# Optimization experiments

Hardware: AMD Instinct MI355X
Metric: run time of the kernel (lower is better)

Reference implementation:

```python
"""Hybrid bidirectional backbone layer for a diffusion / flow-matching generator over latent tokens.

Each layer: adaLN-modulated RMSNorm -> ONE combined input projection whose columns are partitioned
among two parallel token mixers (HGRN2 gated linear recurrence with state expansion, scanned in
raster order; GLA gated linear attention with a low-rank data-dependent decay, scanned in
column-major order), both bidirectional and chunkwise, each widened Mamba-style with a SiLU gate
path; each branch is projected to D_MODEL, merged by per-channel sigmoid gates from the input,
then one output projection and a gated residual add. Context tokens form an un-noised prefix of
the same trunk: they are modulated by c_ctx, read only context, and every latent scan starts from
its direction's final context state. A final RMSNorm closes the trunk.

Inputs: x (BATCH, SEQ, D_MODEL), c (BATCH, D_MODEL), ctx (BATCH, CTX_LEN, D_MODEL), c_ctx (D_MODEL,)
plus per-layer parameters. Output: (BATCH, SEQ, D_MODEL) latent stream.
"""
import jax, jax.numpy as jnp
from jax import lax
import numpy as np

D_MODEL = 2048
BATCH = 2
SEQ = 8192
DEPTH = 1

GRID_W = 64
CTX_LEN = 256
CHUNK = 64
EPS = 1e-6
A_HEADS = 16
A_DK = 128
A_DV = 128
A_KW = A_HEADS * A_DK
A_VW = A_HEADS * A_DV
B_HEADS = 4
B_DK = 256
B_DV = 512
B_KW = B_HEADS * B_DK
B_VW = B_HEADS * B_DV
B_RANK = 16
GATE_NORMALIZER = 16.0
IN_COLS = (A_KW, A_VW, A_KW, A_KW, A_VW, B_KW, B_KW, B_VW, B_RANK, B_RANK, B_VW, D_MODEL, D_MODEL)
N_IN = sum(IN_COLS)


def rms_norm(x, g):
    xf = x.astype(jnp.float32)
    y = xf * lax.rsqrt(jnp.mean(xf * xf, axis=-1, keepdims=True) + EPS)
    return (y * g.astype(jnp.float32)).astype(x.dtype)


def heads(t, n_heads):
    b, l, w = t.shape
    return t.reshape(b, l, n_heads, w // n_heads).transpose(0, 2, 1, 3)


def unheads(t):
    b, h, l, d = t.shape
    return t.transpose(0, 2, 1, 3).reshape(b, l, h * d)


def to_colmajor(t):
    b, l, w = t.shape
    rows = l // GRID_W
    return t.reshape(b, rows, GRID_W, w).transpose(0, 2, 1, 3).reshape(b, l, w)


def from_colmajor(t):
    b, l, w = t.shape
    rows = l // GRID_W
    return t.reshape(b, GRID_W, rows, w).transpose(0, 2, 1, 3).reshape(b, l, w)


def identity(t):
    return t


def chunked_gated_scan(q, k, v, log_f, s0):
    """S_t = diag(exp(log_f_t)) S_{t-1} + k_t v_t^T ; o_t = S_t^T q_t, chunkwise over CHUNK tokens.
    q, k, log_f: (B, H, L, dk); v: (B, H, L, dv); s0: (B, H, dk, dv). Returns o (B, H, L, dv), S_L."""
    out_dtype = v.dtype
    b, h, l, dk = q.shape
    dv = v.shape[-1]
    n = l // CHUNK

    def chunks(t):
        return jnp.moveaxis(t.astype(jnp.float32).reshape(b, h, n, CHUNK, t.shape[-1]), 2, 0)

    incl = jnp.tril(jnp.ones((CHUNK, CHUNK), dtype=bool))[:, :, None]

    def step(state, inp):
        qc, kc, vc, lfc = inp
        cum = jnp.cumsum(lfc, axis=-2)
        o_inter = jnp.einsum('bhcd,bhde->bhce', qc * jnp.exp(cum), state)
        rel = cum[:, :, :, None, :] - cum[:, :, None, :, :]
        decay = jnp.exp(jnp.where(incl, rel, -jnp.inf))
        scores = jnp.einsum('bhid,bhjd,bhijd->bhij', qc, kc, decay)
        o_intra = jnp.einsum('bhij,bhje->bhie', scores, vc)
        last = cum[:, :, -1:, :]
        k_to_end = kc * jnp.exp(last - cum)
        new_state = jnp.exp(last[:, :, 0, :])[..., None] * state + jnp.einsum('bhcd,bhce->bhde', k_to_end, vc)
        return new_state, o_inter + o_intra

    s_final, o = lax.scan(step, s0.astype(jnp.float32), (chunks(q), chunks(k), chunks(v), chunks(log_f)))
    o = jnp.moveaxis(o, 0, 2).reshape(b, h, l, dv)
    return o.astype(out_dtype), s_final


def bidirectional_scan(q, k_fwd, k_bwd, v, lf_fwd, lf_bwd, s0_fwd, s0_bwd):
    o_f, s_f = chunked_gated_scan(q, k_fwd, v, lf_fwd, s0_fwd)
    o_b, s_b = chunked_gated_scan(jnp.flip(q, 2), jnp.flip(k_bwd, 2), jnp.flip(v, 2), jnp.flip(lf_bwd, 2), s0_bwd)
    return o_f + jnp.flip(o_b, 2), s_f, s_b


def group_rms_gate(o, n_heads, g, gate):
    b, l, w = o.shape
    of = o.astype(jnp.float32).reshape(b, l, n_heads, w // n_heads)
    of = of * lax.rsqrt(jnp.mean(of * of, axis=-1, keepdims=True) + EPS)
    return (of.reshape(b, l, w) * g.astype(jnp.float32)).astype(gate.dtype) * jax.nn.silu(gate)


def hybrid_mixer(h, w_in, lb, gk_w, gk_b, a_norm_g, b_norm_g, w_pa, w_pb, w_out, states, latent, with_output):
    split_at = [int(s) for s in np.cumsum(IN_COLS)[:-1]]
    (a_q, a_i, a_ff, a_fb, a_g, b_q, b_k, b_v, b_rf, b_rb, b_g, m_a, m_b) = jnp.split(
        jnp.einsum('bld,dn->bln', h, w_in), split_at, axis=-1)
    s_af0, s_ab0, s_bf0, s_bb0 = states

    lb = lb.astype(jnp.float32)
    f_f = lb[:A_KW] + (1.0 - lb[:A_KW]) * jax.nn.sigmoid(a_ff.astype(jnp.float32))
    f_b = lb[A_KW:] + (1.0 - lb[A_KW:]) * jax.nn.sigmoid(a_fb.astype(jnp.float32))
    o_a, s_af, s_ab = bidirectional_scan(
        heads(a_q, A_HEADS), heads(1.0 - f_f, A_HEADS), heads(1.0 - f_b, A_HEADS), heads(a_i, A_HEADS),
        heads(jnp.log(f_f), A_HEADS), heads(jnp.log(f_b), A_HEADS), s_af0, s_ab0)

    order, unorder = (to_colmajor, from_colmajor) if latent else (identity, identity)
    lf_bf = jax.nn.log_sigmoid(jnp.einsum('blr,rk->blk', b_rf, gk_w[0]).astype(jnp.float32)
                               + gk_b[0].astype(jnp.float32)) / GATE_NORMALIZER
    lf_bb = jax.nn.log_sigmoid(jnp.einsum('blr,rk->blk', b_rb, gk_w[1]).astype(jnp.float32)
                               + gk_b[1].astype(jnp.float32)) / GATE_NORMALIZER
    kb = heads(order(b_k), B_HEADS)
    o_b, s_bf, s_bb = bidirectional_scan(
        heads(order(b_q), B_HEADS) * (B_DK ** -0.5), kb, kb, heads(order(b_v), B_HEADS),
        heads(order(lf_bf), B_HEADS), heads(order(lf_bb), B_HEADS), s_bf0, s_bb0)
    new_states = (s_af, s_ab, s_bf, s_bb)
    if not with_output:
        return None, new_states

    o_a = group_rms_gate(unheads(o_a), A_HEADS, a_norm_g, a_g)
    o_b = group_rms_gate(unorder(unheads(o_b)), B_HEADS, b_norm_g, b_g)
    y = (jax.nn.sigmoid(m_a) * jnp.einsum('blv,vd->bld', o_a, w_pa)
         + jax.nn.sigmoid(m_b) * jnp.einsum('blv,vd->bld', o_b, w_pb))
    return jnp.einsum('bld,de->ble', y, w_out), new_states


def setup_inputs(seed: int = 0) -> dict:
    key = jax.random.key(seed)
    ks = jax.random.split(key, 20)
    f32 = jnp.float32
    nrm = lambda k, shape, s: jax.random.normal(k, shape, f32) * s
    return {
        'x': nrm(ks[0], (BATCH, SEQ, D_MODEL), 1.0),
        'c': nrm(ks[1], (BATCH, D_MODEL), 1.0),
        'ctx': nrm(ks[2], (BATCH, CTX_LEN, D_MODEL), 1.0),
        'c_ctx': nrm(ks[3], (D_MODEL,), 1.0),
        'w_ada': nrm(ks[4], (DEPTH, D_MODEL, 3 * D_MODEL), 0.5 * D_MODEL ** -0.5),
        'b_ada': nrm(ks[5], (DEPTH, 3 * D_MODEL), 0.01),
        'norm_g': 1.0 + nrm(ks[6], (DEPTH, D_MODEL), 0.1),
        'w_in': nrm(ks[7], (DEPTH, D_MODEL, N_IN), D_MODEL ** -0.5),
        'hgrn_lb_logits': nrm(ks[8], (DEPTH + 1, 2 * A_KW), 0.5),
        'gla_w_gk': nrm(ks[9], (DEPTH, 2, B_RANK, B_KW), B_RANK ** -0.5),
        'gla_b_gk': nrm(ks[10], (DEPTH, 2, B_KW), 0.1),
        'hgrn_onorm_g': 1.0 + nrm(ks[11], (DEPTH, A_VW), 0.1),
        'gla_onorm_g': 1.0 + nrm(ks[12], (DEPTH, B_VW), 0.1),
        'w_pa': nrm(ks[13], (DEPTH, A_VW, D_MODEL), A_VW ** -0.5),
        'w_pb': nrm(ks[14], (DEPTH, B_VW, D_MODEL), B_VW ** -0.5),
        'w_out': nrm(ks[15], (DEPTH, D_MODEL, D_MODEL), D_MODEL ** -0.5),
        'final_norm_g': 1.0 + nrm(ks[16], (D_MODEL,), 0.1),
    }


def reference(x, c, ctx, c_ctx, w_ada, b_ada, norm_g, w_in, hgrn_lb_logits, gla_w_gk, gla_b_gk,
              hgrn_onorm_g, gla_onorm_g, w_pa, w_pb, w_out, final_norm_g):
    b = x.shape[0]
    lower_bounds = jnp.cumsum(jax.nn.softmax(hgrn_lb_logits.astype(jnp.float32), axis=0), axis=0)
    for l in range(DEPTH):
        shift, scale, gate = jnp.split(jnp.einsum('bd,de->be', jax.nn.silu(c), w_ada[l]) + b_ada[l], 3, axis=-1)
        shift_c, scale_c, gate_c = jnp.split(jnp.einsum('d,de->e', jax.nn.silu(c_ctx), w_ada[l]) + b_ada[l], 3, axis=-1)
        params = (w_in[l], lower_bounds[l], gla_w_gk[l], gla_b_gk[l], hgrn_onorm_g[l], gla_onorm_g[l],
                  w_pa[l], w_pb[l], w_out[l])
        zero_states = (jnp.zeros((b, A_HEADS, A_DK, A_DV), jnp.float32), jnp.zeros((b, A_HEADS, A_DK, A_DV), jnp.float32),
                       jnp.zeros((b, B_HEADS, B_DK, B_DV), jnp.float32), jnp.zeros((b, B_HEADS, B_DK, B_DV), jnp.float32))
        last = l == DEPTH - 1
        h_ctx = rms_norm(ctx, norm_g[l]) * (1.0 + scale_c) + shift_c
        y_ctx, ctx_states = hybrid_mixer(h_ctx, *params, zero_states, latent=False, with_output=not last)
        h_x = rms_norm(x, norm_g[l]) * (1.0 + scale[:, None, :]) + shift[:, None, :]
        y_x, _ = hybrid_mixer(h_x, *params, ctx_states, latent=True, with_output=True)
        x = x + gate[:, None, :] * y_x
        if not last:
            ctx = ctx + gate_c * y_ctx
    return rms_norm(x, final_norm_g)
```

## Files before the change

### kernel.hip

```cpp
#include <hip/hip_runtime.h>
#include <cstdio>
#include <cstdint>

#define LAS __attribute__((address_space(3)))
typedef unsigned short u16;
typedef short bf16x8 __attribute__((ext_vector_type(8)));
typedef float f32x2 __attribute__((ext_vector_type(2)));
typedef float f32x4 __attribute__((ext_vector_type(4)));
typedef float f32x16 __attribute__((ext_vector_type(16)));
typedef unsigned u32x2 __attribute__((ext_vector_type(2)));
typedef unsigned u32x4 __attribute__((ext_vector_type(4)));
typedef __bf16 bf16x2_t __attribute__((ext_vector_type(2)));
typedef _Float16 f16x2_t __attribute__((ext_vector_type(2)));

constexpr int D = 2048, NB = 2, SEQ = 8192, LCTX = 256;
constexpr int M_LAT = NB * SEQ;
constexpr int M_ALL = M_LAT + NB * LCTX;
constexpr int N_IN = 20512;
constexpr int NCHUNK = M_ALL / 32;
constexpr float EPS = 1e-6f;
constexpr int NSCAN_ROWS = 12544;
constexpr int NGATE_ROWS = 8192;

constexpr size_t WS_PDONE = 1024;
constexpr size_t WS_BAR = 4096;
constexpr size_t WS_FLG = WS_BAR + 16384;
constexpr size_t WS_MOD = WS_FLG + 64 * 256 * 4 * 4;
constexpr size_t WS_SSO = WS_MOD + 3 * 6144 * 4;
constexpr size_t WS_SSA = WS_SSO + (size_t)M_LAT * 32 * 4;
constexpr size_t WS_SSB = WS_SSA + (size_t)M_LAT * 64 * 4;
constexpr size_t WS_WTG = WS_SSB + (size_t)M_LAT * 64 * 4;
constexpr size_t WS_H   = WS_WTG + (size_t)NGATE_ROWS * D * 2;
constexpr size_t WS_WTS = WS_H + (size_t)M_ALL * D * 2;
constexpr size_t WS_LFB = WS_WTS;
constexpr size_t WS_R   = WS_LFB + (size_t)2 * NCHUNK * 1024 * 32 * 2;
constexpr size_t WS_AQ  = WS_R + (size_t)NCHUNK * 32 * 32 * 4;
constexpr size_t WS_AV  = WS_AQ + (size_t)NCHUNK * 2048 * 32 * 2;
constexpr size_t WS_ALF = WS_AV + (size_t)NCHUNK * 2048 * 32 * 2;
constexpr size_t WS_BQ  = WS_ALF + (size_t)2 * NCHUNK * 2048 * 32 * 2;
constexpr size_t WS_BK  = WS_BQ + (size_t)NCHUNK * 1024 * 32 * 2;
constexpr size_t WS_BV  = WS_BK + (size_t)NCHUNK * 1024 * 32 * 2;
constexpr size_t WS_MGA = WS_BV + (size_t)NCHUNK * 2048 * 32 * 2;
constexpr size_t WS_END = WS_MGA + (size_t)M_LAT * 2048 * 2;
constexpr size_t WS_MGB = WS_AQ;
constexpr size_t WS_Y   = WS_ALF;
constexpr size_t WS_WTP = WS_ALF + (size_t)M_LAT * 2048 * 2;
static_assert(WS_WTS + (size_t)NSCAN_ROWS * D * 2 <= WS_R, "LFB overlay");
static_assert(WS_MGB + (size_t)M_LAT * 2048 * 2 <= WS_AV, "MGB overlay");
static_assert(WS_WTP + (size_t)3 * D * D * 2 <= WS_BQ, "WTP overlay");
static_assert(WS_END <= (size_t)672137216, "workspace");

constexpr int LDS_BYTES = 155648;

struct Params {
    const float *x, *c, *ctx, *c_ctx, *w_ada, *b_ada, *norm_g, *w_in, *lb_logits, *gk_w, *gk_b, *onorm_a, *onorm_b, *w_pa, *w_pb, *w_out, *final_g;
    float* out; unsigned char* ws;
    int ph_lo, ph_hi;
};

__device__ __forceinline__ unsigned pk_bf16(float lo, float hi) { f32x2 v = {lo, hi}; return __builtin_bit_cast(unsigned, __builtin_convertvector(v, bf16x2_t)); }
__device__ __forceinline__ unsigned pk_f16(float lo, float hi) { f32x2 v = {lo, hi}; return __builtin_bit_cast(unsigned, __builtin_convertvector(v, f16x2_t)); }
__device__ __forceinline__ float bf_lo(unsigned w) { return __uint_as_float(w << 16); }
__device__ __forceinline__ float bf_hi(unsigned w) { return __uint_as_float(w & 0xffff0000u); }
__device__ __forceinline__ float bf_sel(unsigned w, int hi) { return hi ? bf_hi(w) : bf_lo(w); }
__device__ __forceinline__ float h_sel(unsigned w, int hi) { return (float)__builtin_bit_cast(_Float16, (u16)(hi ? (w >> 16) : (w & 0xffffu))); }
__device__ __forceinline__ float sigmoidf_(float v) { return __builtin_amdgcn_rcpf(1.0f + __builtin_amdgcn_exp2f(v * -1.4426950408889634f)); }
__device__ __forceinline__ float wave_sum(float v) {
#pragma unroll
    for (int o = 1; o < 64; o <<= 1) v += __shfl_xor(v, o);
    return v;
}
#define LDS_WAIT() asm volatile("s_waitcnt lgkmcnt(0)" ::: "memory")
#define VM_WAIT() asm volatile("s_waitcnt vmcnt(0)" ::: "memory")

namespace pg8 {
constexpr int BM = 256, BK = 64, HALF = 128, HTB = HALF * BK * 2, STAGE_BYTES = 8 * HTB, KD = 2048, NT = KD / BK;
__device__ __forceinline__ int lds_byte(int r, int c) { const int st = (r >> 4) * 2 + (c >> 5), rr = r & 15, cc = c & 31, ob = rr * 64 + cc * 2; return st * 1024 + (ob ^ (((ob >> 9) & 1) << 5)); }
__device__ __forceinline__ void stage_rc(int b, int& R, int& C) { const int st = b / 1024, sb = b % 1024, swz = sb ^ (((sb >> 9) & 1) << 5); R = (st >> 1) * 16 + swz / 64; C = (st & 1) * 32 + (swz % 64) / 2; }
__device__ __forceinline__ int perm32(int rho) { const int n = rho >> 4, i = rho & 15; return 8 * (i >> 2) + 4 * n + (i & 3); }

struct Unit { const char* A; const char* B; unsigned mode; unsigned hstepA; unsigned kstepA; int pm, pn; };
__device__ __forceinline__ unsigned voffA_of(unsigned mode, int R, int C) {
    if (mode == 0u) return (unsigned)(R * KD + C) * 2u;
    if (mode == 1u) return (unsigned)(R * 64 * KD + C) * 2u;
    if (mode == 2u) return (unsigned)((((R >> 5) * 64 + (C >> 5)) * 1024) + (R & 31) * 32 + (C & 31)) * 2u;
    return (unsigned)((((R & 63) * 4 * 64 + (C >> 5)) * 1024) + (R >> 6) * 32 + (C & 31)) * 2u;
}

template <class Epi, class Sched, bool TRANS, bool PERM_A, bool PERM_B>
__device__ __forceinline__ void gemm_phase(LAS unsigned char* lds, const Sched& S, const Epi& E) {
    const int tid = threadIdx.x, wid = __builtin_amdgcn_readfirstlane(tid >> 6), lane = tid & 63, wr = wid >> 2, wc = wid & 3, fr = lane & 15, fq = lane >> 4;
    int RaA[2], CA[2]; unsigned voffB[2];
#pragma unroll
    for (int i = 0; i < 2; ++i) { int R, C; stage_rc(tid * 16 + i * 8192, R, C);
        RaA[i] = PERM_A ? ((R & ~31) + perm32(R & 31)) : R; CA[i] = C; const int Rb = PERM_B ? ((R & ~31) + perm32(R & 31)) : R;
        voffB[i] = (unsigned)(Rb * KD + C) * 2u; }
    constexpr size_t kstep = (size_t)(BK * 2);
    constexpr size_t hstepB = (size_t)HALF * KD * 2;
    const unsigned ldsw = (unsigned)wid * 1024u;
    const int aoff = lds_byte(wr * 64 + fr, fq * 8), boff = lds_byte(wc * 32 + fr, fq * 8);
#define PG8_SA(b, h) (((b) * 2 + (h)) * HTB)
#define PG8_SB(b, h) ((4 + (b) * 2 + (h)) * HTB)
#define PG8_STAGE(bufoff, gbase, voff) do { _Pragma("unroll") for (int _i = 0; _i < 2; ++_i) \
        __builtin_amdgcn_global_load_lds((const unsigned*)((const char*)(gbase) + (voff)[_i]), (LAS unsigned*)(lds + (bufoff) + ldsw + _i * 8192), 16, 0, 0); } while (0)
#define PG8_LDA(dst, b, h) do { _Pragma("unroll") for (int m = 0; m < 4; ++m) _Pragma("unroll") for (int k = 0; k < 2; ++k) dst[m][k] = *(const LAS bf16x8*)(lds + PG8_SA(b, h) + aoff + m * 2048 + k * 1024); } while (0)
#define PG8_LDB(dst, b, h) do { _Pragma("unroll") for (int n = 0; n < 2; ++n) _Pragma("unroll") for (int k = 0; k < 2; ++k) dst[n][k] = *(const LAS bf16x8*)(lds + PG8_SB(b, h) + boff + n * 2048 + k * 1024); } while (0)
#define PG8_MMA(ai, bj, At, Bt) do { __builtin_amdgcn_s_setprio(1); _Pragma("unroll") for (int m = 0; m < 4; ++m) _Pragma("unroll") for (int n = 0; n < 2; ++n) _Pragma("unroll") for (int k = 0; k < 2; ++k) \
        acc[ai][bj][m][n] = TRANS ? __builtin_amdgcn_mfma_f32_16x16x32_bf16(Bt[n][k], At[m][k], acc[ai][bj][m][n], 0, 0, 0) \
                                  : __builtin_amdgcn_mfma_f32_16x16x32_bf16(At[m][k], Bt[n][k], acc[ai][bj][m][n], 0, 0, 0); __builtin_amdgcn_s_setprio(0); } while (0)
#define PG8_WAIT_V(n) asm volatile("s_waitcnt vmcnt(" #n ")" ::: "memory")
#define PG8_WAIT_L(n) asm volatile("s_waitcnt lgkmcnt(" #n ")" ::: "memory")
#define PG8_BAR __builtin_amdgcn_s_barrier()
#define PG8_SCHED __builtin_amdgcn_sched_barrier(0)
    Unit cur, nxt; int ui = 0;
    if (!S.next(0, cur)) return;
    f32x4 acc[2][2][4][2];
#pragma unroll
    for (int a = 0; a < 2; ++a)
#pragma unroll
        for (int b = 0; b < 2; ++b)
#pragma unroll
            for (int m = 0; m < 4; ++m)
#pragma unroll
                for (int n = 0; n < 2; ++n) acc[a][b][m][n] = (f32x4){0.f, 0.f, 0.f, 0.f};
    bf16x8 At[4][2], B0[2][2], B1[2][2];
    const char* cA = cur.A; const char* cB = cur.B;
    unsigned vA[2] = {voffA_of(cur.mode, RaA[0], CA[0]), voffA_of(cur.mode, RaA[1], CA[1])};
    size_t hA = cur.hstepA, kA = cur.kstepA;
    PG8_STAGE(PG8_SB(0, 0), cB, voffB); PG8_STAGE(PG8_SA(0, 0), cA, vA); PG8_STAGE(PG8_SB(0, 1), cB + hstepB, voffB); PG8_STAGE(PG8_SA(0, 1), cA + hA, vA);
    if (wr == 1) PG8_BAR;
    PG8_WAIT_V(4); PG8_BAR;
    PG8_STAGE(PG8_SB(1, 0), cB + kstep, voffB); PG8_STAGE(PG8_SA(1, 0), cA + kA, vA); PG8_STAGE(PG8_SB(1, 1), cB + hstepB + kstep, voffB);
    PG8_WAIT_V(6); PG8_BAR;
    for (;;) {
        const bool has_next = S.next(ui + 1, nxt);
        const char* nA = has_next ? nxt.A : cA; const char* nB = has_next ? nxt.B : cB;
        unsigned vN[2]; size_t hN, kN;
        if (has_next) { vN[0] = voffA_of(nxt.mode, RaA[0], CA[0]); vN[1] = voffA_of(nxt.mode, RaA[1], CA[1]); hN = nxt.hstepA; kN = nxt.kstepA; } else { vN[0] = vA[0]; vN[1] = vA[1]; hN = hA; kN = kA; }
        for (int t = 0; t < NT; t += 2) {
            const bool last = (t == NT - 2);
            const char* a1 = cA + (size_t)(t + 1) * kA;
            const char* a2 = last ? nA : cA + (size_t)(t + 2) * kA; const char* b2 = last ? nB : cB + (size_t)(t + 2) * kstep;
            const char* a3 = a2 + (last ? kN : kA); const char* b3 = b2 + kstep;
            unsigned v2[2] = {last ? vN[0] : vA[0], last ? vN[1] : vA[1]}; const size_t h2 = last ? hN : hA;
            PG8_LDB(B0, 0, 0); PG8_SCHED; PG8_LDA(At, 0, 0); PG8_STAGE(PG8_SA(1, 1), a1 + hA, vA);
            PG8_WAIT_L(8); PG8_BAR; PG8_WAIT_L(0); PG8_MMA(0, 0, At, B0); PG8_BAR; PG8_SCHED;
            PG8_LDB(B1, 0, 1); PG8_STAGE(PG8_SB(0, 0), b2, voffB);
            PG8_BAR; PG8_WAIT_L(0); PG8_MMA(0, 1, At, B1); PG8_BAR;
            PG8_LDA(At, 0, 1); PG8_STAGE(PG8_SA(0, 0), a2, v2);
            PG8_BAR; PG8_WAIT_L(0); PG8_MMA(1, 0, At, B0); PG8_BAR; PG8_SCHED;
            PG8_STAGE(PG8_SB(0, 1), b2 + hstepB, voffB);
            PG8_WAIT_V(6); PG8_BAR; PG8_MMA(1, 1, At, B1); PG8_BAR;
            PG8_LDB(B0, 1, 0); PG8_SCHED; PG8_LDA(At, 1, 0); PG8_STAGE(PG8_SA(0, 1), a2 + h2, v2);
            PG8_WAIT_L(8); PG8_BAR; PG8_WAIT_L(0); PG8_MMA(0, 0, At, B0); PG8_BAR; PG8_SCHED;
            PG8_LDB(B1, 1, 1); PG8_STAGE(PG8_SB(1, 0), b3, voffB);
            PG8_BAR; PG8_WAIT_L(0); PG8_MMA(0, 1, At, B1); PG8_BAR;
            PG8_LDA(At, 1, 1); PG8_STAGE(PG8_SA(1, 0), a3, v2);
            PG8_BAR; PG8_WAIT_L(0); PG8_MMA(1, 0, At, B0); PG8_BAR; PG8_SCHED;
            PG8_STAGE(PG8_SB(1, 1), b3 + hstepB, voffB);
            PG8_WAIT_V(6); PG8_BAR; PG8_MMA(1, 1, At, B1); PG8_BAR;
        }
        E(acc, cur, wr, wc, fr, fq);
        if (!has_next) break;
#pragma unroll
        for (int a = 0; a < 2; ++a)
#pragma unroll
            for (int b = 0; b < 2; ++b)
#pragma unroll
                for (int m = 0; m < 4; ++m)
#pragma unroll
                    for (int n = 0; n < 2; ++n) acc[a][b][m][n] = (f32x4){0.f, 0.f, 0.f, 0.f};
        cur = nxt; cA = nA; cB = nB; vA[0] = vN[0]; vA[1] = vN[1]; hA = hN; kA = kN; ++ui;
    }
    PG8_WAIT_V(0);
    if (wr == 0) PG8_BAR;
    PG8_BAR;
#undef PG8_SA
#undef PG8_SB
#undef PG8_STAGE
#undef PG8_LDA
#undef PG8_LDB
#undef PG8_MMA
#undef PG8_WAIT_V
#undef PG8_WAIT_L
#undef PG8_BAR
#undef PG8_SCHED
}
}

typedef f32x4 AccT[2][2][4][2];

struct SchedScan {
    int G, c; const char* h; const char* wts;
    __device__ __forceinline__ bool next(int i, pg8::Unit& u) const {
        const int L = i * G + c;
        if (L >= 64 * 49 + 2 * 37) return false;
        int pm, pn;
        if (L < 64 * 49) { pm = L & 63; pn = L >> 6; }
        else { const int r = L - 64 * 49; pm = 64 + (r & 1); int q = r >> 1; pn = (q < 24) ? 8 + q : 36 + (q - 24); }
        u.pm = pm; u.pn = pn; u.B = wts + (size_t)pn * 256 * 4096;
        if (pn >= 32 && pm < 64) {
            const int b = pm >> 5, pp = pm & 31;
            u.A = h + (size_t)(b * 8192 + 2 * pp) * 4096; u.mode = 1u; u.hstepA = 4096u; u.kstepA = 128u;
        } else { u.A = h + (size_t)pm * 256 * 4096; u.mode = 0u; u.hstepA = 128u * 4096u; u.kstepA = 128u; }
        return true;
    }
};
struct SchedStd {
    int G, c, nN; const char* A; const char* B; unsigned mode;
    __device__ __forceinline__ bool next(int i, pg8::Unit& u) const {
        const int L = i * G + c;
        if (L >= 64 * nN) return false;
        u.pm = L & 63; u.pn = L >> 6; u.B = B + (size_t)u.pn * 256 * 4096; u.mode = mode;
        if (mode == 0u) { u.A = A + (size_t)u.pm * 256 * 4096; u.hstepA = 128u * 4096u; u.kstepA = 128u; }
        else if (mode == 2u) { u.A = A + (size_t)u.pm * 8 * 64 * 2048; u.hstepA = 4u * 64u * 2048u; u.kstepA = 4096u; }
        else { const int bb = u.pm >> 5, pp = u.pm & 31;
            u.A = A + ((size_t)(bb * 256 + (pp >> 3)) * 64 * 1024 + (size_t)(4 * (pp & 7)) * 32) * 2; u.hstepA = 2u * 32u * 2u; u.kstepA = 4096u; }
        return true;
    }
};

struct EpiScan {
    unsigned char* ws; const float* lbl;
    __device__ __forceinline__ void operator()(const AccT& acc, const pg8::Unit& u, int wr, int wc, int fr, int fq) const {
        const int pn = u.pn;
        int kind, pl, W; size_t base;
        if (pn < 8) { kind = 0; pl = pn; W = 2048; base = WS_AQ; }
        else if (pn < 16) { kind = 0; pl = pn - 8; W = 2048; base = WS_AV; }
        else if (pn < 24) { kind = 1; pl = pn - 16; W = 2048; base = WS_ALF; }
        else if (pn < 32) { kind = 2; pl = pn - 24; W = 2048; base = WS_ALF + (size_t)NCHUNK * 2048 * 32 * 2; }
        else if (pn < 36) { kind = 3; pl = pn - 32; W = 1024; base = WS_BQ; }
        else if (pn < 40) { kind = 0; pl = pn - 36; W = 1024; base = WS_BK; }
        else if (pn < 48) { kind = 0; pl = pn - 40; W = 2048; base = WS_BV; }
        else { kind = 4; pl = 0; W = 32; base = WS_R; }
#pragma unroll
        for (int bj = 0; bj < 2; ++bj)
#pragma unroll
            for (int n = 0; n < 2; ++n) {
                const int ch = pl * 256 + bj * 128 + wc * 32 + n * 16 + fr;
                float lb = 0.f;
                if (kind == 1 || kind == 2) { const int li = (kind == 2 ? 2048 : 0) + ch; lb = sigmoidf_(lbl[li] - lbl[4096 + li]); }
#pragma unroll
                for (int ai = 0; ai < 2; ++ai)
#pragma unroll
                    for (int q = 0; q < 2; ++q) {
                        const int chunk = u.pm * 8 + ai * 4 + wr * 2 + q;
                        f32x4 v0 = acc[ai][bj][2 * q][n], v1 = acc[ai][bj][2 * q + 1][n];
                        if (kind == 4) {
                            if (wc == 0 && bj == 0) { float* dst = (float*)(ws + base) + ((size_t)chunk * 32 + (n * 16 + fr)) * 32 + 8 * fq; *(f32x4*)dst = v0; *(f32x4*)(dst + 4) = v1; }
                        } else {
                            u32x4 w;
                            if (kind == 1 || kind == 2) {
                                float t[8] = {v0[0], v0[1], v0[2], v0[3], v1[0], v1[1], v1[2], v1[3]};
#pragma unroll
                                for (int e = 0; e < 8; ++e) t[e] = __log2f(lb + (1.0f - lb) * sigmoidf_(t[e]));
                                w.x = pk_f16(t[0], t[1]); w.y = pk_f16(t[2], t[3]); w.z = pk_f16(t[4], t[5]); w.w = pk_f16(t[6], t[7]);
                            } else {
                                if (kind == 3) { v0 = v0 * 0.0625f; v1 = v1 * 0.0625f; }
                                w.x = pk_bf16(v0[0], v0[1]); w.y = pk_bf16(v0[2], v0[3]); w.z = pk_bf16(v1[0], v1[1]); w.w = pk_bf16(v1[2], v1[3]);
                            }
                            const int chs = (pn >= 32 && pn < 40) ? ((ch & ~255) | ((ch & 1) << 7) | ((ch & 255) >> 1)) : ch;
                            u16* dst = (u16*)(ws + base) + (((size_t)chunk * 4 + fq) * W + chs) * 8;
                            *(u32x4*)dst = w;
                        }
                    }
            }
    }
};

struct EpiGate {
    unsigned char* ws; u16* OA; u16* OB; const float* gain_a; const float* gain_b; const unsigned* pdone;
    __device__ __forceinline__ void operator()(const AccT& acc, const pg8::Unit& u, int wr, int wc, int fr, int fq) const {
        const int pn = u.pn;
        const int row0 = u.pm * 256 + wr * 64 + fr;
        if (pn < 8 || pn >= 24) {
            unsigned spins = 0;
            while (__hip_atomic_load(pdone + u.pm * 4, __ATOMIC_RELAXED, __HIP_MEMORY_SCOPE_AGENT) < 64u) { __builtin_amdgcn_s_sleep(8); if (++spins > (1u << 22)) break; }
            __builtin_amdgcn_fence(__ATOMIC_ACQUIRE, "agent");
        }
        if (pn >= 16) {
            u16* MG = (u16*)(ws + (pn < 24 ? WS_MGA : WS_MGB));
            const int col0 = ((pn - 16) & 7) * 256 + wc * 32 + 8 * fq;
#pragma unroll
            for (int ai = 0; ai < 2; ++ai)
#pragma unroll
                for (int m = 0; m < 4; ++m) { u16* rowp = MG + (size_t)(row0 + ai * 128 + m * 16) * 2048 + col0;
#pragma unroll
                    for (int bj = 0; bj < 2; ++bj) { const f32x4 v0 = acc[ai][bj][m][0], v1 = acc[ai][bj][m][1]; u32x4 w;
                        w.x = pk_bf16(sigmoidf_(v0[0]), sigmoidf_(v0[1])); w.y = pk_bf16(sigmoidf_(v0[2]), sigmoidf_(v0[3]));
                        w.z = pk_bf16(sigmoidf_(v1[0]), sigmoidf_(v1[1])); w.w = pk_bf16(sigmoidf_(v1[2]), sigmoidf_(v1[3]));
                        *(u32x4*)(rowp + bj * 128) = w; } }
        } else {
            const bool isA = pn < 8; const int pl = isA ? pn : pn - 8;
            u16* O = isA ? OA : OB; const float* gain = isA ? gain_a : gain_b;
            const float* SS = (const float*)(ws + (isA ? WS_SSA : WS_SSB));
            const int col0 = pl * 256 + wc * 32 + 8 * fq;
            f32x4 g[2][2];
#pragma unroll
            for (int bj = 0; bj < 2; ++bj) { g[bj][0] = *(const f32x4*)(gain + col0 + bj * 128); g[bj][1] = *(const f32x4*)(gain + col0 + bj * 128 + 4); }
#pragma unroll
            for (int ai = 0; ai < 2; ++ai)
#pragma unroll
                for (int m = 0; m < 4; ++m) {
                    const int row = row0 + ai * 128 + m * 16;
                    float rstd[2];
                    if (isA) {
#pragma unroll
                        for (int bj = 0; bj < 2; ++bj) { const f32x4 s = *(const f32x4*)(SS + (size_t)row * 64 + (pl * 2 + bj) * 4); rstd[bj] = rsqrtf(((s[0] + s[1]) + (s[2] + s[3])) * (1.0f / 128.0f) + EPS); }
                    } else {
                        const float* sp = SS + (size_t)row * 64 + (pl >> 1) * 16; float t = 0.f;
#pragma unroll
                        for (int k = 0; k < 4; ++k) { const f32x4 s = *(const f32x4*)(sp + 4 * k); t += (s[0] + s[1]) + (s[2] + s[3]); }
                        rstd[0] = rstd[1] = rsqrtf(t * (1.0f / 512.0f) + EPS);
                    }
                    size_t tb;
                    if (isA) tb = ((size_t)(row >> 5) * 64) * 1024 + (size_t)(row & 31) * 32;
                    else { const int bb = row >> 13, t = row & 8191, ps = (t & 63) * 128 + (t >> 6); tb = ((size_t)(bb * 256 + (ps >> 5)) * 64) * 1024 + (size_t)(ps & 31) * 32; }
                    u16* rowp = O + tb + (size_t)(col0 >> 5) * 1024 + (col0 & 31);
#pragma unroll
                    for (int bj = 0; bj < 2; ++bj) {
                        const u32x4 ov = *(const u32x4*)(rowp + bj * 4 * 1024);
                        const f32x4 a0 = acc[ai][bj][m][0], a1 = acc[ai][bj][m][1];
                        float o[8] = {bf_lo(ov.x), bf_hi(ov.x), bf_lo(ov.y), bf_hi(ov.y), bf_lo(ov.z), bf_hi(ov.z), bf_lo(ov.w), bf_hi(ov.w)};
                        float gt[8] = {a0[0], a0[1], a0[2], a0[3], a1[0], a1[1], a1[2], a1[3]};
                        float gg[8] = {g[bj][0][0], g[bj][0][1], g[bj][0][2], g[bj][0][3], g[bj][1][0], g[bj][1][1], g[bj][1][2], g[bj][1][3]};
#pragma unroll
                        for (int e = 0; e < 8; ++e) o[e] = (o[e] * rstd[bj] * gg[e]) * (gt[e] * sigmoidf_(gt[e]));
                        u32x4 w; w.x = pk_bf16(o[0], o[1]); w.y = pk_bf16(o[2], o[3]); w.z = pk_bf16(o[4], o[5]); w.w = pk_bf16(o[6], o[7]);
                        *(u32x4*)(rowp + bj * 4 * 1024) = w;
                    }
                }
        }
    }
};
constexpr int NAG_SCAN = 8;
constexpr int NH_SHARED = 7;
struct SchedHelp {
    int id; int n_first; const char* A; const char* B;
    __device__ __forceinline__ bool next(int i, pg8::Unit& u) const {
        int pm, tile;
        if (i < n_first) { const int L = i * 128 + id; pm = L & 63; tile = 16 + (L >> 6); }
        else { int L;
            if (id < 128) { if (i - n_first >= NH_SHARED) return false; L = (i - n_first) * 128 + id; }
            else { L = 128 * NH_SHARED + i * 64 + (id - 128); if (L >= 1024) return false; }
            const int r = L >> 6, q = L & 63, ti = q >> 2, bb = q & 1, side = (q >> 1) & 1;
            pm = bb * 32 + (side ? 16 + r : 15 - r); tile = ti < 8 ? ti : 24 + (ti - 8); }
        u.pm = pm; u.pn = tile; u.A = A + (size_t)pm * 256 * 4096; u.B = B + (size_t)tile * 256 * 4096; u.mode = 0u; u.hstepA = 128u * 4096u; u.kstepA = 128u;
        return true;
    }
};
struct SchedTiles {
    int G, c, tile0, nT; const char* A; const char* B;
    __device__ __forceinline__ bool next(int i, pg8::Unit& u) const {
        const int L = i * G + c;
        if (L >= 64 * nT) return false;
        u.pm = L & 63; u.pn = tile0 + (L >> 6); u.A = A + (size_t)u.pm * 256 * 4096; u.B = B + (size_t)u.pn * 256 * 4096; u.mode = 0u; u.hstepA = 128u * 4096u; u.kstepA = 128u;
        return true;
    }
};

template <int SECOND> struct EpiY {
    unsigned char* ws;
    __device__ __forceinline__ void operator()(const AccT& acc, const pg8::Unit& u, int wr, int wc, int fr, int fq) const {
        const u16* MG = (const u16*)(ws + (SECOND ? WS_MGB : WS_MGA)); u16* Y = (u16*)(ws + WS_Y);
        const int row0 = u.pm * 256 + wr * 64 + fr, col0 = u.pn * 256 + wc * 32 + 8 * fq;
#pragma unroll
        for (int ai = 0; ai < 2; ++ai)
#pragma unroll
            for (int m = 0; m < 4; ++m) { const int row = row0 + ai * 128 + m * 16;
#pragma unroll
                for (int bj = 0; bj < 2; ++bj) {
                    const u32x4 mv = *(const u32x4*)(MG + (size_t)row * 2048 + col0 + bj * 128);
                    const f32x4 a0 = acc[ai][bj][m][0], a1 = acc[ai][bj][m][1];
                    float o[8] = {a0[0] * bf_lo(mv.x), a0[1] * bf_hi(mv.x), a0[2] * bf_lo(mv.y), a0[3] * bf_hi(mv.y), a1[0] * bf_lo(mv.z), a1[1] * bf_hi(mv.z), a1[2] * bf_lo(mv.w), a1[3] * bf_hi(mv.w)};
                    u16* yp = Y + (size_t)row * 2048 + col0 + bj * 128;
                    if (SECOND) { const u32x4 yv = *(const u32x4*)yp;
                        o[0] += bf_lo(yv.x); o[1] += bf_hi(yv.x); o[2] += bf_lo(yv.y); o[3] += bf_hi(yv.y); o[4] += bf_lo(yv.z); o[5] += bf_hi(yv.z); o[6] += bf_lo(yv.w); o[7] += bf_hi(yv.w); }
                    u32x4 w; w.x = pk_bf16(o[0], o[1]); w.y = pk_bf16(o[2], o[3]); w.z = pk_bf16(o[4], o[5]); w.w = pk_bf16(o[6], o[7]);
                    *(u32x4*)yp = w;
                } }
    }
};

struct SchedY {
    int G, c; const char* OA; const char* OB; const char* WP;
    __device__ __forceinline__ bool next(int i, pg8::Unit& u) const {
        const int L = (i >> 1) * G + c;
        if (L >= 512) return false;
        const int pm = L & 63, pn = L >> 6; u.pm = pm; u.kstepA = 4096u;
        if ((i & 1) == 0) { u.pn = pn | 0x100; u.mode = 2u; u.A = OA + (size_t)pm * 8 * 64 * 2048; u.hstepA = 4u * 64u * 2048u; u.B = WP + (size_t)pn * 256 * 4096; }
        else { u.pn = pn; u.mode = 3u; const int bb = pm >> 5, pp = pm & 31;
            u.A = OB + ((size_t)(bb * 256 + (pp >> 3)) * 64 * 1024 + (size_t)(4 * (pp & 7)) * 32) * 2; u.hstepA = 2u * 32u * 2u; u.B = WP + (size_t)2048 * 4096 + (size_t)pn * 256 * 4096; }
        return true;
    }
};
struct EpiY2 {
    unsigned char* ws;
    __device__ __forceinline__ void operator()(const AccT& acc, const pg8::Unit& u, int wr, int wc, int fr, int fq) const {
        pg8::Unit v = u; v.pn = u.pn & 0xff;
        if (u.pn & 0x100) { EpiY<0> e{ws}; e(acc, v, wr, wc, fr, fq); } else { EpiY<1> e{ws}; e(acc, v, wr, wc, fr, fq); }
    }
};

struct EpiOut {
    const float* x; float* out; const float* mod; float* sso;
    __device__ __forceinline__ void operator()(const AccT& acc, const pg8::Unit& u, int wr, int wc, int fr, int fq) const {
        const int row0 = u.pm * 256 + wr * 64 + fr, col0 = u.pn * 256 + wc * 32 + 4 * fq;
        const float* gate = mod + (size_t)(u.pm >> 5) * 6144 + 4096;
        f32x4 gv[2][2];
#pragma unroll
        for (int bj = 0; bj < 2; ++bj)
#pragma unroll
            for (int n = 0; n < 2; ++n) gv[bj][n] = *(const f32x4*)(gate + col0 + bj * 128 + n * 16);
#pragma unroll
        for (int ai = 0; ai < 2; ++ai)
#pragma unroll
            for (int mh = 0; mh < 2; ++mh) {
                f32x4 xv[2][2][2];
#pragma unroll
                for (int mm = 0; mm < 2; ++mm) { const size_t off = (size_t)(row0 + ai * 128 + (2 * mh + mm) * 16) * 2048 + col0;
#pragma unroll
                    for (int bj = 0; bj < 2; ++bj)
#pragma unroll
                        for (int n = 0; n < 2; ++n) xv[mm][bj][n] = *(const f32x4*)(x + off + bj * 128 + n * 16); }
#pragma unroll
                for (int mm = 0; mm < 2; ++mm) { const int m = 2 * mh + mm; const int row = row0 + ai * 128 + m * 16; const size_t off = (size_t)row * 2048 + col0; float s = 0.f;
#pragma unroll
                    for (int bj = 0; bj < 2; ++bj)
#pragma unroll
                        for (int n = 0; n < 2; ++n) { const f32x4 o = xv[mm][bj][n] + gv[bj][n] * acc[ai][bj][m][n];
                            *(f32x4*)(out + off + bj * 128 + n * 16) = o; s += (o[0] * o[0] + o[1] * o[1]) + (o[2] * o[2] + o[3] * o[3]); }
                    s += __shfl_xor(s, 16); s += __shfl_xor(s, 32);
                    if (fq == 0) sso[(size_t)row * 32 + u.pn * 4 + wc] = s; }
            }
    }
};

__device__ __forceinline__ void transpose_item(const float* W, int N, int n0, int k0, u16* WTrow0, LAS float* scr, int lane) {
    float tv[32];
#pragma unroll
    for (int i = 0; i < 32; ++i) tv[i] = W[(size_t)(k0 + 2 * i + (lane >> 5)) * N + n0 + (lane & 31)];
#pragma unroll
    for (int i = 0; i < 32; ++i) scr[(2 * i + (lane >> 5)) * 33 + (lane & 31)] = tv[i];
    LDS_WAIT(); asm volatile("" ::: "memory");
    const int c = lane & 7;
#pragma unroll
    for (int j = 0; j < 4; ++j) { const int n = (lane >> 3) + 8 * j; const LAS float* s = scr + (8 * c) * 33 + n;
        u32x4 o; o.x = pk_bf16(s[0 * 33], s[1 * 33]); o.y = pk_bf16(s[2 * 33], s[3 * 33]); o.z = pk_bf16(s[4 * 33], s[5 * 33]); o.w = pk_bf16(s[6 * 33], s[7 * 33]);
        *(u32x4*)(WTrow0 + (size_t)n * 2048 + k0 + 8 * c) = o; }
    LDS_WAIT(); asm volatile("" ::: "memory");
}

__device__ __forceinline__ void phase0(const Params& p, LAS unsigned char* lds) {
    const int tid = threadIdx.x, wid = tid >> 6, lane = tid & 63;
    unsigned char* ws = p.ws;
    if (blockIdx.x < 192) {
        LAS float* sl = (LAS float*)lds;
        LAS float* red = (LAS float*)lds + 6144;
        for (int i = tid; i < 3 * 2048; i += 512) { const int v = i >> 11, d = i & 2047; const float cv = (v < 2) ? p.c[v * 2048 + d] : p.c_ctx[d]; sl[i] = cv * sigmoidf_(cv); }
        __syncthreads();
        const int cg4 = tid & 7, kl = tid >> 3;
        const int col = blockIdx.x * 32 + cg4 * 4;
        f32x4 a0 = {0, 0, 0, 0}, a1 = {0, 0, 0, 0}, a2 = {0, 0, 0, 0};
#pragma unroll 8
        for (int k = kl; k < 2048; k += 64) { const f32x4 w = *(const f32x4*)(p.w_ada + (size_t)k * 6144 + col); a0 += sl[k] * w; a1 += sl[2048 + k] * w; a2 += sl[4096 + k] * w; }
        LAS float* rp = red + tid * 12;
#pragma unroll
        for (int e = 0; e < 4; ++e) { rp[e] = a0[e]; rp[4 + e] = a1[e]; rp[8 + e] = a2[e]; }
        __syncthreads();
        if (tid < 96) { const int v = tid >> 5, cc = tid & 31, g4 = cc >> 2, e = cc & 3; float s = 0.f;
            for (int k = 0; k < 64; ++k) s += red[(k * 8 + g4) * 12 + v * 4 + e];
            ((float*)(ws + WS_MOD))[v * 6144 + blockIdx.x * 32 + cc] = s + p.b_ada[blockIdx.x * 32 + cc]; }
        __syncthreads();
    }
    LAS float* scr = (LAS float*)(lds + 65536 + wid * 8448);
    const int gw = blockIdx.x * 8 + wid, NGW = gridDim.x * 8;
    constexpr int I_IN = 32 * 641;
    u16* WTS = (u16*)(ws + WS_WTS); u16* WTG = (u16*)(ws + WS_WTG);
    for (int it = gw; it < I_IN; it += NGW) {
        const int kb = it / 641, cb = it - kb * 641, n0 = cb * 32;
        u16* dst;
        if (n0 < 8192) dst = WTS + (size_t)n0 * 2048;
        else if (n0 < 10240) dst = WTG + (size_t)(n0 - 8192) * 2048;
        else if (n0 < 14336) dst = WTS + (size_t)(8192 + n0 - 10240) * 2048;
        else if (n0 == 14336) dst = WTS + (size_t)12288 * 2048;
        else if (n0 < 16416) dst = WTG + (size_t)(2048 + n0 - 14368) * 2048;
        else dst = WTG + (size_t)(4096 + n0 - 16416) * 2048;
        transpose_item(p.w_in, N_IN, n0, kb * 64, dst, scr, lane);
    }
    { u32x4* z = (u32x4*)(WTS + (size_t)12320 * 2048); const int nz = 224 * 2048 * 2 / 16;
      for (int i = blockIdx.x * 512 + tid; i < nz; i += gridDim.x * 512) z[i] = (u32x4){0u, 0u, 0u, 0u}; }
}

__device__ __forceinline__ void phase_wtp(const Params& p, LAS unsigned char* lds, int part, int nparts) {
    const int tid = threadIdx.x, wid = tid >> 6, lane = tid & 63;
    LAS float* scr = (LAS float*)(lds + wid * 8448);
    const int gw = part * 8 + wid, NGW = nparts * 8;
    u16* WTP = (u16*)(p.ws + WS_WTP);
    for (int it = gw; it < 3 * 2048; it += NGW) {
        const int which = it >> 11, r = it & 2047;
        const float* W = which == 0 ? p.w_pa : (which == 1 ? p.w_pb : p.w_out);
        const int kb = r >> 6, cb = r & 63;
        transpose_item(W, 2048, cb * 32, kb * 64, WTP + (size_t)which * 2048 * 2048 + (size_t)(cb * 32) * 2048, scr, lane);
    }
    __syncthreads();
}

__device__ __forceinline__ void phase1(const Params& p) {
    const int tid = threadIdx.x, wid = tid >> 6, lane = tid & 63;
    const float* mod = (const float*)(p.ws + WS_MOD);
    u16* H = (u16*)(p.ws + WS_H);
    for (int i = blockIdx.x * 512 + tid; i < 64 * 256 * 4; i += gridDim.x * 512) ((unsigned*)(p.ws + WS_FLG))[i] = 0u;
    if (blockIdx.x == 0 && tid < 64) ((unsigned*)(p.ws + WS_PDONE))[tid * 4] = 0u;
    if (blockIdx.x == 0 && tid == 64) *(unsigned*)(p.ws + 256) = 0u;
    for (int m0 = 2 * (blockIdx.x * 8 + wid); m0 < M_ALL; m0 += 2 * gridDim.x * 8) {
        f32x4 xv[2][8]; float ss[2] = {0.f, 0.f};
#pragma unroll
        for (int rr = 0; rr < 2; ++rr) { const int m = m0 + rr;
            const float* src = (m < M_LAT) ? p.x + (size_t)m * D : p.ctx + (size_t)(m - M_LAT) * D;
            const f32x4* s4 = (const f32x4*)src + lane;
#pragma unroll
            for (int j = 0; j < 8; ++j) xv[rr][j] = s4[64 * j]; }
#pragma unroll
        for (int rr = 0; rr < 2; ++rr)
#pragma unroll
            for (int j = 0; j < 8; ++j) ss[rr] += (xv[rr][j][0] * xv[rr][j][0] + xv[rr][j][1] * xv[rr][j][1]) + (xv[rr][j][2] * xv[rr][j][2] + xv[rr][j][3] * xv[rr][j][3]);
#pragma unroll
        for (int rr = 0; rr < 2; ++rr) { const int m = m0 + rr;
            const int v = (m < M_LAT) ? (m >> 13) : 2;
            const float rstd = rsqrtf(wave_sum(ss[rr]) * (1.0f / D) + EPS);
            u32x2* o8 = (u32x2*)(H + (size_t)m * D) + lane;
#pragma unroll
            for (int j = 0; j < 8; ++j) { const int col = 4 * (lane + 64 * j);
                const f32x4 g = *(const f32x4*)(p.norm_g + col), sh = *(const f32x4*)(mod + v * 6144 + col), sc = *(const f32x4*)(mod + v * 6144 + 2048 + col);
                const f32x4 y = (xv[rr][j] * rstd * g) * (sc + 1.0f) + sh;
                o8[64 * j] = (u32x2){pk_bf16(y[0], y[1]), pk_bf16(y[2], y[3])}; } }
    }
}

__device__ __forceinline__ void phase2b(const Params& p, LAS unsigned char* lds) {
    const int tid = threadIdx.x;
    const float* R = (const float*)(p.ws + WS_R);
    u16* LFB = (u16*)(p.ws + WS_LFB);
    LAS float* rs = (LAS float*)lds;
    float w[2][2][16], bias[2][2];
#pragma unroll
    for (int d = 0; d < 2; ++d)
#pragma unroll
        for (int cc = 0; cc < 2; ++cc) { bias[d][cc] = p.gk_b[d * 1024 + cc * 512 + tid];
#pragma unroll
            for (int r = 0; r < 16; ++r) w[d][cc][r] = p.gk_w[(size_t)(d * 16 + r) * 1024 + cc * 512 + tid]; }
    int buf = 0;
    for (int chunk = blockIdx.x; chunk < NCHUNK; chunk += gridDim.x, buf ^= 1) {
        LAS float* rb = rs + buf * 1024;
        { const f32x2 v = *(const f32x2*)(R + (size_t)chunk * 1024 + 2 * tid); *(LAS f32x2*)(rb + 2 * tid) = v; }
        __syncthreads();
#pragma unroll
        for (int d = 0; d < 2; ++d)
        {
            float run[2] = {0.f, 0.f};
#pragma unroll 1
            for (int t8i = 0; t8i < 4; ++t8i) {
                const int t8 = d ? 3 - t8i : t8i;
                float z[2][8];
#pragma unroll
                for (int cc = 0; cc < 2; ++cc)
#pragma unroll
                    for (int e = 0; e < 8; ++e) z[cc][e] = bias[d][cc];
#pragma unroll
                for (int r = 0; r < 16; ++r) {
                    LAS float* ra = rb + (d * 16 + r) * 32 + t8 * 8; asm volatile("" : "+v"(ra));
                    const f32x4 r0 = *(const LAS f32x4*)ra, r1 = *(const LAS f32x4*)(ra + 4);
#pragma unroll
                    for (int cc = 0; cc < 2; ++cc) { const float ww = w[d][cc][r];
#pragma unroll
                        for (int e = 0; e < 4; ++e) { z[cc][e] = __builtin_fmaf(r0[e], ww, z[cc][e]); z[cc][4 + e] = __builtin_fmaf(r1[e], ww, z[cc][4 + e]); } }
                }
#pragma unroll
                for (int cc = 0; cc < 2; ++cc) {
                    float zz[8];
#pragma unroll
                    for (int e = 0; e < 8; ++e) zz[e] = z[cc][e];
#pragma unroll
                    for (int e = 0; e < 8; ++e) { const float a = fabsf(zz[e]); zz[e] = (fminf(zz[e], 0.f) - __logf(1.0f + __expf(-a))) * (0.0625f * 1.4426950408889634f); }
#pragma unroll
                    for (int e_ = 0; e_ < 8; ++e_) { const int e = d ? 7 - e_ : e_; run[cc] += zz[e]; zz[e] = run[cc]; }
                    u32x4 o; o.x = pk_f16(zz[0], zz[1]); o.y = pk_f16(zz[2], zz[3]); o.z = pk_f16(zz[4], zz[5]); o.w = pk_f16(zz[6], zz[7]);
                    const int ch = cc * 512 + tid, chs = (ch & ~255) | ((ch & 1) << 7) | ((ch & 255) >> 1);
                    *(u32x4*)(LFB + ((((size_t)d * NCHUNK + chunk) * 4 + t8) * 1024 + chs) * 8) = o;
                }
            }
        }
    }
    __syncthreads();
}

__device__ __forceinline__ bf16x8 pack8(const f32x16& x, int s) {
    u32x4 pk; pk.x = pk_bf16(x[8 * s + 0], x[8 * s + 1]); pk.y = pk_bf16(x[8 * s + 2], x[8 * s + 3]); pk.z = pk_bf16(x[8 * s + 4], x[8 * s + 5]); pk.w = pk_bf16(x[8 * s + 6], x[8 * s + 7]);
    return __builtin_bit_cast(bf16x8, pk);
}
__device__ __forceinline__ unsigned rot16(unsigned x) { return (x >> 16) | (x << 16); }
template <int NW> __device__ __forceinline__ void maybe_rev(unsigned (&w)[NW], bool rev) {
    unsigned r[NW];
#pragma unroll
    for (int k = 0; k < NW; ++k) r[k] = rot16(w[NW - 1 - k]);
#pragma unroll
    for (int k = 0; k < NW; ++k) w[k] = rev ? r[k] : w[k];
}
__device__ __forceinline__ void ld16(unsigned (&w)[8], const u16* p) { const u32x4 a = *(const u32x4*)p, b = *(const u32x4*)(p + 8); w[0] = a.x; w[1] = a.y; w[2] = a.z; w[3] = a.w; w[4] = b.x; w[5] = b.y; w[6] = b.z; w[7] = b.w; }
__device__ __forceinline__ void ld16q(unsigned (&w)[8], const u16* p, size_t qstride) { const u32x4 a = *(const u32x4*)p, b = *(const u32x4*)(p + qstride); w[0] = a.x; w[1] = a.y; w[2] = a.z; w[3] = a.w; w[4] = b.x; w[5] = b.y; w[6] = b.z; w[7] = b.w; }
__device__ __forceinline__ void ld32(unsigned (&w)[16], const u16* p) {
#pragma unroll
    for (int k = 0; k < 4; ++k) { const u32x4 a = *(const u32x4*)(p + 8 * k); w[4 * k] = a.x; w[4 * k + 1] = a.y; w[4 * k + 2] = a.z; w[4 * k + 3] = a.w; }
}

#define DSR128(dst, addr, off) asm volatile("ds_read_b128 %0, %1 offset:%2" : "=v"(dst) : "v"(addr), "i"(off))
#define SBAR() do { asm volatile("s_waitcnt lgkmcnt(0)" ::: "memory"); __builtin_amdgcn_s_barrier(); asm volatile("" ::: "memory"); } while (0)
__device__ __forceinline__ f32x2 h2_sel(unsigned w0, unsigned w1, int hi) { return (f32x2){h_sel(w0, hi), h_sel(w1, hi)}; }
__device__ __forceinline__ f32x2 bf2_sel(unsigned w0, unsigned w1, int hi) { return (f32x2){bf_sel(w0, hi), bf_sel(w1, hi)}; }
#define GLD128(dst, ptr) asm volatile("global_load_dwordx4 %0, %1, off" : "=v"(dst) : "v"(ptr) : "memory")
#define GLD128_SC1(dst, ptr, off) asm volatile("global_load_dwordx4 %0, %1, off offset:%2 sc1" : "=v"(dst) : "v"(ptr), "i"(off) : "memory")
__device__ __forceinline__ unsigned wsel(const u32x4 (&v)[2], int w) { return v[w >> 2][w & 3]; }
__device__ __forceinline__ float vmul(float a, float b) { float r; asm("v_mul_f32_e32 %0, %1, %2" : "=v"(r) : "v"(a), "v"(b)); return r; }
__device__ __forceinline__ float vmul_v(float a, float b) { float r; asm volatile("v_mul_f32_e32 %0, %1, %2" : "=v"(r) : "v"(a), "v"(b)); return r; }
#define VEXP(dst, src) asm volatile("v_exp_f32_e32 %0, %1" : "=v"(dst) : "v"(src))
#define VEXPN(dst, src) asm volatile("v_exp_f32_e64 %0, -%1" : "=v"(dst) : "v"(src))
__device__ __forceinline__ float vmul_t(float a, float b) { float r; asm("s_nop 1\n\tv_mul_f32_e32 %0, %1, %2" : "=v"(r) : "v"(a), "v"(b)); return r; }
template <int DK, bool IS_A, int DIRC>
__device__ __forceinline__ void producer_loop(const Params& p, LAS unsigned char* lds, int b, int hh, int quarter, int pair, int pw, int ptid, int lane) {
    constexpr int QSTR = DK * 2 + 16, RSTR = 80;
    constexpr int OFF_KS = 32 * QSTR, OFF_KST = 2 * 32 * QSTR, OFF_VT = OFF_KST + DK * RSTR, OFF_DD = OFF_VT + 128 * RSTR, OFF_PD = OFF_DD + DK * 4, BUFB = OFF_PD + 4 * 32 * RSTR;
    constexpr int dir = DIRC;
    constexpr int NS = IS_A ? 6 : 14;
    const int h = lane >> 5, l31 = lane & 31;
    unsigned char* ws = p.ws;
    const u16* Qg = (const u16*)(ws + (IS_A ? WS_AQ : WS_BQ));
    const u16* Kg = (const u16*)(ws + WS_BK);
    const u16* Vg = (const u16*)(ws + (IS_A ? WS_AV : WS_BV));
    const u16* LFg = IS_A ? (const u16*)(ws + WS_ALF) + (size_t)dir * NCHUNK * 2048 * 32 : (const u16*)(ws + WS_LFB) + (size_t)dir * NCHUNK * 1024 * 32;
    unsigned* flg = (unsigned*)(ws + WS_FLG) + pair * 1024;
    const u16* Ogc = (const u16*)p.out + (IS_A ? 0 : (size_t)M_LAT * 2048);
    (void)ptid; (void)Kg;
#define STEP_CHUNK(k, is_ctx_, lc_, cidx_) const bool is_ctx_ = (k) < 8; const int lc_ = is_ctx_ ? (dir ? 7 - (k) : (k)) : (dir ? 263 - (k) : (k) - 8); const int cidx_ = is_ctx_ ? 512 + b * 8 + lc_ : b * 256 + lc_;
#define PD_LOADS(kq_, PD4) do { \
        STEP_CHUNK(kq_, icf, lcf, cidxf); (void)icf; (void)cidxf; \
        const u16* src = Ogc + ((size_t)(b * 256 + lcf) * 64 + (IS_A ? hh * 4 : hh * 16 + quarter * 4) + pw) * 1024 + lane * 8; \
        GLD128_SC1(PD4[0], src, 0); GLD128_SC1(PD4[1], src, 1024); \
    } while (0)
#define PD_ISSUE(kk, PD4) do { const int kq2_ = ((kk) >= 136 && (kk) < 264) ? (kk) : 136; PD_LOADS(kq2_, PD4); } while (0)
#define PD_FIRST(kk, PD4) do { if ((kk) == 136) { \
        STEP_CHUNK(136, icg, lcg, cidxg); (void)icg; (void)cidxg; unsigned spins = 0; \
        while (__hip_atomic_load(flg + lcg * 4 + pw, __ATOMIC_RELAXED, __HIP_MEMORY_SCOPE_AGENT) == 0u) { __builtin_amdgcn_s_sleep(2); if (++spins > (1u << 22)) break; } \
        PD_LOADS(136, PD4); \
        asm volatile("s_waitcnt vmcnt(0)" : "+v"(PD4[0]), "+v"(PD4[1])); } } while (0)
#define PD_STORE(PD4) do { _Pragma("unroll") for (int j_ = 0; j_ < 2; ++j_) *(LAS u32x4*)(buf + OFF_PD + (pw * 32 + 16 * j_ + (lane >> 2)) * RSTR + (lane & 3) * 16) = PD4[j_]; } while (0)
#define BUF_PTRS(kk) LAS unsigned char* buf = lds + ((kk) & 1) * BUFB; LAS unsigned char* QS = buf; LAS unsigned char* KS = buf + OFF_KS; LAS unsigned char* KST = buf + OFF_KST; LAS unsigned char* VT = buf + OFF_VT; LAS float* DD = (LAS float*)(buf + OFF_DD);
#define WAITV(n, ...) asm volatile("s_waitcnt vmcnt(" #n ")" : __VA_ARGS__)
    if (IS_A) {
        const int c = 32 * pw + l31, th = h;
#define LOAD_A(LF, QW, VW, kk) do { const int kl_ = (kk) < 264 ? (kk) : 263; STEP_CHUNK(kl_, ic, lc, cidx); (void)lc; (void)ic; \
            const size_t eo = (((size_t)cidx * 4 + 2 * th) * 2048 + hh * 128 + c) * 8; \
            GLD128(LF[0], LFg + eo); GLD128(LF[1], LFg + eo + 2048 * 8); GLD128(QW[0], Qg + eo); GLD128(QW[1], Qg + eo + 2048 * 8); GLD128(VW[0], Vg + eo); GLD128(VW[1], Vg + eo + 2048 * 8); } while (0)
#define PROC_A(LF, QW, VW, kk, PC, PN) do { \
            BUF_PTRS(kk) \
            PD_FIRST(kk, PC); \
            PD_ISSUE((kk) + 1, PN); \
            asm volatile("s_waitcnt vmcnt(10)" : "+v"(LF[0]), "+v"(LF[1]), "+v"(QW[0]), "+v"(QW[1]), "+v"(VW[0]), "+v"(VW[1]));     \
            float E[16], kk_[16]; float run = 1.f; \
            _Pragma("unroll") for (int it_ = 0; it_ < 16; ++it_) { const int it = dir ? 15 - it_ : it_; const float f = __builtin_amdgcn_exp2f(h_sel(wsel(LF, it >> 1), it & 1)); run = vmul_t(run, f); E[it] = run; kk_[it] = 1.0f - f; } \
            const float other = __shfl_xor(run, 32); \
            const float pre = (dir ? (th == 0) : (th == 1)) ? other : 1.0f; \
            unsigned kst[8]; \
            _Pragma("unroll") for (int it = 0; it < 16; it += 2) { \
                float ks2[2]; \
                _Pragma("unroll") for (int e = 0; e < 2; ++e) { const int i2 = it + e; const float ev = vmul(E[i2], pre); const float qs = vmul(bf_sel(wsel(QW, i2 >> 1), i2 & 1), ev); ks2[e] = vmul_t(kk_[i2], __builtin_amdgcn_rcpf(fmaxf(ev, 1e-30f))); \
                    const int i = 16 * th + i2; \
                    *(LAS u16*)(QS + i * QSTR + c * 2) = (u16)(pk_bf16(qs, 0.f) & 0xffffu); \
                    *(LAS u16*)(KS + i * QSTR + c * 2) = (u16)(pk_bf16(ks2[e], 0.f) & 0xffffu); } \
                kst[it >> 1] = pk_bf16(ks2[0], ks2[1]); \
            } \
            if (dir ? (th == 0) : (th == 1)) DD[c] = vmul(dir ? E[0] : E[15], pre); \
            *(LAS u32x4*)(KST + c * RSTR + th * 32) = (u32x4){kst[0], kst[1], kst[2], kst[3]}; \
            *(LAS u32x4*)(KST + c * RSTR + th * 32 + 16) = (u32x4){kst[4], kst[5], kst[6], kst[7]}; \
            *(LAS u32x4*)(VT + c * RSTR + th * 32) = VW[0]; \
            *(LAS u32x4*)(VT + c * RSTR + th * 32 + 16) = VW[1]; \
            asm volatile("s_waitcnt vmcnt(8)" : "+v"(PC[0]), "+v"(PC[1]));     \
            PD_STORE(PC); \
        } while (0)
        static_assert(NS == 6 || !IS_A, "wait counts");
        u32x4 lf0[2], q0_[2], v0_[2], lf1[2], q1_[2], v1_[2]; u32x4 pe[2], po[2];
        LOAD_A(lf0, q0_, v0_, 0); PD_ISSUE(0, pe); LOAD_A(lf1, q1_, v1_, 1);
#pragma unroll 1
        for (int k = 0; k < 264; k += 2) {
            PROC_A(lf0, q0_, v0_, k, pe, po); LOAD_A(lf0, q0_, v0_, k + 2); SBAR();
            PROC_A(lf1, q1_, v1_, k + 1, po, pe); LOAD_A(lf1, q1_, v1_, k + 3); SBAR();
        }
        asm volatile("s_waitcnt vmcnt(0)" ::: "memory");
#undef LOAD_A
#undef PROC_A
    } else {
        const int cp = 32 * pw + l31, th = h;
        const int col = ptid & 127, thv = ptid >> 7;
#define LOAD_B(LF, QW, KW, VW, kk) do { const int kl_ = (kk) < 264 ? (kk) : 263; STEP_CHUNK(kl_, ic, lc, cidx); (void)lc; (void)ic; \
            const size_t eo = (((size_t)cidx * 4 + 2 * th) * 1024 + hh * 256 + cp) * 8; const size_t evv = (((size_t)cidx * 4 + 2 * thv) * 2048 + hh * 512 + quarter * 128 + col) * 8; \
            GLD128(LF[0][0], LFg + eo); GLD128(LF[0][1], LFg + eo + 1024 * 8); GLD128(LF[1][0], LFg + eo + 128 * 8); GLD128(LF[1][1], LFg + eo + 128 * 8 + 1024 * 8); \
            GLD128(KW[0][0], Kg + eo); GLD128(KW[0][1], Kg + eo + 1024 * 8); GLD128(KW[1][0], Kg + eo + 128 * 8); GLD128(KW[1][1], Kg + eo + 128 * 8 + 1024 * 8); \
            GLD128(QW[0][0], Qg + eo); GLD128(QW[0][1], Qg + eo + 1024 * 8); GLD128(QW[1][0], Qg + eo + 128 * 8); GLD128(QW[1][1], Qg + eo + 128 * 8 + 1024 * 8); \
            GLD128(VW[0], Vg + evv); GLD128(VW[1], Vg + evv + 2048 * 8); } while (0)
#define PROC_B(LF, QW, KW, VW, kk, PC, PN) do { \
            BUF_PTRS(kk) \
            PD_FIRST(kk, PC); \
            PD_ISSUE((kk) + 1, PN); \
            asm volatile("s_waitcnt vmcnt(18)" : "+v"(LF[0][0]), "+v"(LF[0][1]), "+v"(LF[1][0]), "+v"(LF[1][1]), "+v"(KW[0][0]), "+v"(KW[0][1]), "+v"(KW[1][0]), "+v"(KW[1][1]), \
                         "+v"(QW[0][0]), "+v"(QW[0][1]), "+v"(QW[1][0]), "+v"(QW[1][1]), "+v"(VW[0]), "+v"(VW[1]));     \
            const bool tail = dir ? (th == 0) : (th == 1); \
            unsigned kst0[8], kst1[8]; float dd0 = 0.f, dd1 = 0.f; \
            float en0, in0, en1, in1;     \
            { const float c0 = h_sel(wsel(LF[0], 0), 0), c1 = h_sel(wsel(LF[1], 0), 0); VEXP(en0, c0); VEXPN(in0, c0); VEXP(en1, c1); VEXPN(in1, c1); } \
            float kap = 0.f, kbp = 0.f; \
            _Pragma("unroll") for (int it = 0; it < 16; ++it) { \
                const float e0 = en0, i0 = in0, e1 = en1, i1 = in1; \
                if (it < 15) { const float c0 = h_sel(wsel(LF[0], (it + 1) >> 1), (it + 1) & 1), c1 = h_sel(wsel(LF[1], (it + 1) >> 1), (it + 1) & 1); VEXP(en0, c0); VEXPN(in0, c0); VEXP(en1, c1); VEXPN(in1, c1); } \
                if (it == (dir ? 0 : 15)) { dd0 = e0; dd1 = e1; } \
                const float qs0 = vmul_v(bf_sel(wsel(QW[0], it >> 1), it & 1), e0), qs1 = vmul_v(bf_sel(wsel(QW[1], it >> 1), it & 1), e1); \
                const float ka = vmul_v(bf_sel(wsel(KW[0], it >> 1), it & 1), i0), kb = vmul_v(bf_sel(wsel(KW[1], it >> 1), it & 1), i1); \
                const int i = 16 * th + it; \
                *(LAS unsigned*)(QS + i * QSTR + cp * 4) = pk_bf16(qs0, qs1); \
                *(LAS unsigned*)(KS + i * QSTR + cp * 4) = pk_bf16(ka, kb); \
                if (it & 1) { kst0[it >> 1] = pk_bf16(kap, ka); kst1[it >> 1] = pk_bf16(kbp, kb); } \
                kap = ka; kbp = kb; \
            } \
            if (tail) { *(LAS f32x2*)(DD + 2 * cp) = (f32x2){dd0, dd1}; } \
            *(LAS u32x4*)(KST + (2 * cp) * RSTR + th * 32) = (u32x4){kst0[0], kst0[1], kst0[2], kst0[3]}; \
            *(LAS u32x4*)(KST + (2 * cp) * RSTR + th * 32 + 16) = (u32x4){kst0[4], kst0[5], kst0[6], kst0[7]}; \
            *(LAS u32x4*)(KST + (2 * cp + 1) * RSTR + th * 32) = (u32x4){kst1[0], kst1[1], kst1[2], kst1[3]}; \
            *(LAS u32x4*)(KST + (2 * cp + 1) * RSTR + th * 32 + 16) = (u32x4){kst1[4], kst1[5], kst1[6], kst1[7]}; \
            *(LAS u32x4*)(VT + col * RSTR + thv * 32) = VW[0]; \
            *(LAS u32x4*)(VT + col * RSTR + thv * 32 + 16) = VW[1]; \
            asm volatile("s_waitcnt vmcnt(16)" : "+v"(PC[0]), "+v"(PC[1]));     \
            PD_STORE(PC); \
        } while (0)
        static_assert(NS == 14 || IS_A, "wait counts");
        u32x4 lf0[2][2], q0_[2][2], k0_[2][2], v0_[2], lf1[2][2], q1_[2][2], k1_[2][2], v1_[2]; u32x4 pe[2], po[2];
        LOAD_B(lf0, q0_, k0_, v0_, 0); PD_ISSUE(0, pe); LOAD_B(lf1, q1_, k1_, v1_, 1);
#pragma unroll 1
        for (int k = 0; k < 264; k += 2) {
            PROC_B(lf0, q0_, k0_, v0_, k, pe, po); LOAD_B(lf0, q0_, k0_, v0_, k + 2); SBAR();
            PROC_B(lf1, q1_, k1_, v1_, k + 1, po, pe); LOAD_B(lf1, q1_, k1_, v1_, k + 3); SBAR();
        }
        asm volatile("s_waitcnt vmcnt(0)" ::: "memory");
#undef LOAD_B
#undef PROC_B
    }
#undef WAITV
#undef PD_LOADS
#undef PD_FIRST
#undef PD_ISSUE
#undef PD_STORE
#undef BUF_PTRS
#undef STEP_CHUNK
}

template <int DK, bool IS_A>
__device__ __forceinline__ void scan_unit(const Params& p, LAS unsigned char* lds, int b, int hh, int quarter, int dir, int pair) {
    constexpr int NT = DK / 32;
    constexpr int QSTR = DK * 2 + 16;
    constexpr int RSTR = 80;
    constexpr int OFF_KS = 32 * QSTR, OFF_KST = 2 * 32 * QSTR, OFF_VT = OFF_KST + DK * RSTR, OFF_DD = OFF_VT + 128 * RSTR, OFF_PD = OFF_DD + DK * 4, BUFB = OFF_PD + 4 * 32 * RSTR;
    static_assert(2 * BUFB <= LDS_BYTES, "scan LDS");
    const int tid = threadIdx.x, wid = __builtin_amdgcn_readfirstlane(tid >> 6), lane = tid & 63;
    const int h = lane >> 5, l31 = lane & 31;
    unsigned char* ws = p.ws;
    const u16* Qg = (const u16*)(ws + (IS_A ? WS_AQ : WS_BQ));
    const u16* Kg = (const u16*)(ws + WS_BK);
    const u16* Vg = (const u16*)(ws + (IS_A ? WS_AV : WS_BV));
    const u16* LFg = IS_A ? (const u16*)(ws + WS_ALF) + (size_t)dir * NCHUNK * 2048 * 32 : (const u16*)(ws + WS_LFB) + (size_t)dir * NCHUNK * 1024 * 32;
    unsigned* flg = (unsigned*)(ws + WS_FLG) + pair * 1024;
    const u16* Ogc = (const u16*)p.out + (IS_A ? 0 : (size_t)M_LAT * 2048);
#define STEP_CHUNK(k, is_ctx_, lc_, cidx_) const bool is_ctx_ = (k) < 8; const int lc_ = is_ctx_ ? (dir ? 7 - (k) : (k)) : (dir ? 263 - (k) : (k) - 8); const int cidx_ = is_ctx_ ? 512 + b * 8 + lc_ : b * 256 + lc_;
    if (wid >= 4) {
        const int pw = wid - 4, ptid = tid - 256;
        if (dir) producer_loop<DK, IS_A, 1>(p, lds, b, hh, quarter, pair, pw, ptid, lane);
        else producer_loop<DK, IS_A, 0>(p, lds, b, hh, quarter, pair, pw, ptid, lane);
        SBAR();
    } else {
        const int w = wid;
        u16* Og = (u16*)p.out + (IS_A ? 0 : (size_t)M_LAT * 2048);
        float* SSg = (float*)(ws + (IS_A ? WS_SSA : WS_SSB));
        unsigned* pdone = (unsigned*)(ws + WS_PDONE); (void)pdone; constexpr int PANEL_LAG = 4;
        const int ocol0 = IS_A ? hh * 128 + 32 * w : hh * 512 + quarter * 128 + 32 * w;
        const int sspart = IS_A ? hh * 4 + w : hh * 16 + quarter * 4 + w;
        const int prow = (l31 & 3) + 8 * ((l31 >> 2) & 1) + 4 * ((l31 >> 3) & 1) + 16 * (l31 >> 4);
        f32x16 S[NT];
#pragma unroll
        for (int t = 0; t < NT; ++t)
#pragma unroll
            for (int r = 0; r < 16; ++r) S[t][r] = 0.f;
        unsigned mk[2][4];
#pragma unroll
        for (int s2 = 0; s2 < 2; ++s2)
#pragma unroll
            for (int q = 0; q < 4; ++q) { const int r0 = 8 * s2 + 2 * q; const int j0 = (r0 & 3) + 8 * (r0 >> 2) + 4 * h, j1 = j0 + 1;
                const bool k0 = dir ? (j0 >= l31) : (j0 <= l31), k1 = dir ? (j1 >= l31) : (j1 <= l31);
                mk[s2][q] = (k0 ? 0xffffu : 0u) | (k1 ? 0xffff0000u : 0u); }
        SBAR();
#pragma unroll 1
        for (int k = 0; k < 264; ++k) {
            STEP_CHUNK(k, is_ctx, lc, cidx); (void)cidx;
            LAS unsigned char* buf = lds + (k & 1) * BUFB;
            LAS unsigned char* QS = buf; LAS unsigned char* KS = buf + OFF_KS; LAS unsigned char* KST = buf + OFF_KST; LAS unsigned char* VT = buf + OFF_VT; LAS float* DD = (LAS float*)(buf + OFF_DD);
            const bool fin = k >= 136;
            int row = 0;
            if (!is_ctx) { if (IS_A) row = b * SEQ + 32 * lc + l31; else { const int pp = 32 * lc + l31; row = b * SEQ + (pp & 127) * 64 + (pp >> 7); } }
            u16* otile = Og + ((size_t)(b * 256 + lc) * 64 + (IS_A ? hh * 4 : hh * 16 + quarter * 4) + w) * 1024;
            LAS unsigned char* orow = buf + OFF_PD + (w * 32 + l31) * RSTR + 8 * h;
            bf16x8 vk[2];
            f32x16 OT;
#pragma unroll
            for (int r = 0; r < 16; ++r) OT[r] = 0.f;
            if (!is_ctx) {
                f32x16 PT;
#pragma unroll
                for (int r = 0; r < 16; ++r) PT[r] = 0.f;
                {
                    LAS unsigned char* qa = QS + l31 * QSTR + 16 * h;
                    u32x4 fq[2][2], fk[2][2];
                    DSR128(fq[0][0], qa, 0); DSR128(fk[0][0], qa, OFF_KS); DSR128(fq[0][1], qa, 32); DSR128(fk[0][1], qa, OFF_KS + 32);
#define FSTEP(pp) if constexpr (NT > (pp)) { constexpr int s_ = (pp) & 1; \
                        if constexpr ((pp) + 1 < NT) { DSR128(fq[s_ ^ 1][0], qa, 64 * ((pp) + 1)); DSR128(fk[s_ ^ 1][0], qa, OFF_KS + 64 * ((pp) + 1)); \
                            DSR128(fq[s_ ^ 1][1], qa, 64 * ((pp) + 1) + 32); DSR128(fk[s_ ^ 1][1], qa, OFF_KS + 64 * ((pp) + 1) + 32); \
                            asm volatile("s_waitcnt lgkmcnt(4)" : "+v"(fq[s_][0]), "+v"(fk[s_][0]), "+v"(fq[s_][1]), "+v"(fk[s_][1])); } \
                        else asm volatile("s_waitcnt lgkmcnt(0)" : "+v"(fq[s_][0]), "+v"(fk[s_][0]), "+v"(fq[s_][1]), "+v"(fk[s_][1])); \
                        PT = __builtin_amdgcn_mfma_f32_32x32x16_bf16(__builtin_bit_cast(bf16x8, fk[s_][0]), __builtin_bit_cast(bf16x8, fq[s_][0]), PT, 0, 0, 0); \
                        OT = __builtin_amdgcn_mfma_f32_32x32x16_bf16(pack8(S[pp], 0), __builtin_bit_cast(bf16x8, fq[s_][0]), OT, 0, 0, 0); \
                        PT = __builtin_amdgcn_mfma_f32_32x32x16_bf16(__builtin_bit_cast(bf16x8, fk[s_][1]), __builtin_bit_cast(bf16x8, fq[s_][1]), PT, 0, 0, 0); \
                        OT = __builtin_amdgcn_mfma_f32_32x32x16_bf16(pack8(S[pp], 1), __builtin_bit_cast(bf16x8, fq[s_][1]), OT, 0, 0, 0); \
                        __builtin_amdgcn_sched_barrier(0); }
                    FSTEP(0) FSTEP(1) FSTEP(2) FSTEP(3) FSTEP(4) FSTEP(5) FSTEP(6) FSTEP(7)
#undef FSTEP
                }
#pragma unroll
                for (int s2 = 0; s2 < 2; ++s2) {
                    const u32x2 lo = *(const LAS u32x2*)(VT + (32 * w + l31) * RSTR + (16 * s2 + 4 * h) * 2);
                    const u32x2 hi = *(const LAS u32x2*)(VT + (32 * w + l31) * RSTR + (16 * s2 + 8 + 4 * h) * 2);
                    vk[s2] = __builtin_bit_cast(bf16x8, (u32x4){lo.x, lo.y, hi.x, hi.y});
                    u32x4 pw4 = __builtin_bit_cast(u32x4, pack8(PT, s2));
                    pw4.x &= mk[s2][0]; pw4.y &= mk[s2][1]; pw4.z &= mk[s2][2]; pw4.w &= mk[s2][3];
                    OT = __builtin_amdgcn_mfma_f32_32x32x16_bf16(vk[s2], __builtin_bit_cast(bf16x8, pw4), OT, 0, 0, 0);
                }
                float ss = 0.f;
#pragma unroll
                for (int g = 0; g < 4; ++g) {
                    float o0 = OT[4 * g], o1 = OT[4 * g + 1], o2 = OT[4 * g + 2], o3 = OT[4 * g + 3];
                    if (fin) {
                        const u32x2 pvv = *(const LAS u32x2*)(orow + 16 * g); const unsigned lo = pvv.x, hi = pvv.y;
                        o0 += bf_lo(lo); o1 += bf_hi(lo); o2 += bf_lo(hi); o3 += bf_hi(hi);
                        ss += (o0 * o0 + o1 * o1) + (o2 * o2 + o3 * o3);
                    }
                    *(LAS u32x2*)(orow + 16 * g) = (u32x2){pk_bf16(o0, o1), pk_bf16(o2, o3)};
                }
                asm volatile("s_waitcnt lgkmcnt(0)" ::: "memory");
#pragma unroll
                for (int j = 0; j < 2; ++j) {
                    const u32x4 tv = *(const LAS u32x4*)(buf + OFF_PD + (w * 32 + 16 * j + (lane >> 2)) * RSTR + (lane & 3) * 16);
                    u16* dst = otile + j * 512 + lane * 8;
                    if (fin && !IS_A) *(u32x4*)dst = tv;
                    else asm volatile("global_store_dwordx4 %0, %1, off sc1\n\ts_nop 1" :: "v"(dst), "v"(tv) : "memory");
                }
                if (fin) { ss += __shfl_xor(ss, 32);
                    if (h == 0) { float* sp = SSg + (size_t)row * 64 + sspart; if (IS_A) asm volatile("global_store_dword %0, %1, off sc1" :: "v"(sp), "v"(ss) : "memory"); else *sp = ss; } }
            }
            {
                bf16x8 vf[2];
#pragma unroll
                for (int s2 = 0; s2 < 2; ++s2) vf[s2] = *(const LAS bf16x8*)(VT + (32 * w + l31) * RSTR + (16 * s2 + 8 * h) * 2);
                LAS unsigned char* ka = KST + prow * RSTR + 16 * h;
                LAS unsigned char* da = (LAS unsigned char*)(DD + 8 * h);
                u32x4 kf[2][2];
                DSR128(kf[0][0], ka, 0); DSR128(kf[0][1], ka, 32);
#define USTEP(t) if constexpr (NT > (t)) { constexpr int s_ = (t) & 1; \
                    if constexpr ((t) + 1 < NT) { DSR128(kf[s_ ^ 1][0], ka, 32 * RSTR * ((t) + 1)); DSR128(kf[s_ ^ 1][1], ka, 32 * RSTR * ((t) + 1) + 32); \
                        asm volatile("s_waitcnt lgkmcnt(2)" : "+v"(kf[s_][0]), "+v"(kf[s_][1])); } \
                    else asm volatile("s_waitcnt lgkmcnt(0)" : "+v"(kf[s_][0]), "+v"(kf[s_][1])); \
                    S[t] = __builtin_amdgcn_mfma_f32_32x32x16_bf16(__builtin_bit_cast(bf16x8, kf[s_][0]), vf[0], S[t], 0, 0, 0); \
                    S[t] = __builtin_amdgcn_mfma_f32_32x32x16_bf16(__builtin_bit_cast(bf16x8, kf[s_][1]), vf[1], S[t], 0, 0, 0); \
                    __builtin_amdgcn_sched_barrier(0); }
                USTEP(0) USTEP(1) USTEP(2) USTEP(3) USTEP(4) USTEP(5) USTEP(6) USTEP(7)
#undef USTEP
                f32x4 dd[2][4];
                asm volatile("s_nop 15\n\ts_nop 15" ::: "memory");
                DSR128(dd[0][0], da, 0); DSR128(dd[0][1], da, 16); DSR128(dd[0][2], da, 64); DSR128(dd[0][3], da, 80);
#define DSTEP(t) if constexpr (NT > (t)) { constexpr int s_ = (t) & 1; \
                    if constexpr ((t) + 1 < NT) { DSR128(dd[s_ ^ 1][0], da, 128 * ((t) + 1)); DSR128(dd[s_ ^ 1][1], da, 128 * ((t) + 1) + 16); DSR128(dd[s_ ^ 1][2], da, 128 * ((t) + 1) + 64); DSR128(dd[s_ ^ 1][3], da, 128 * ((t) + 1) + 80); \
                        asm volatile("s_waitcnt lgkmcnt(4)" : "+v"(dd[s_][0]), "+v"(dd[s_][1]), "+v"(dd[s_][2]), "+v"(dd[s_][3])); } \
                    else asm volatile("s_waitcnt lgkmcnt(0)" : "+v"(dd[s_][0]), "+v"(dd[s_][1]), "+v"(dd[s_][2]), "+v"(dd[s_][3])); \
                    _Pragma("unroll") for (int r = 0; r < 4; ++r) { S[t][r] = vmul_v(S[t][r], dd[s_][0][r]); S[t][4 + r] = vmul_v(S[t][4 + r], dd[s_][1][r]); S[t][8 + r] = vmul_v(S[t][8 + r], dd[s_][2][r]); S[t][12 + r] = vmul_v(S[t][12 + r], dd[s_][3][r]); } \
                    asm volatile("" : "+v"(S[t])); __builtin_amdgcn_sched_barrier(0); }
                DSTEP(0) DSTEP(1) DSTEP(2) DSTEP(3) DSTEP(4) DSTEP(5) DSTEP(6) DSTEP(7)
#undef DSTEP
            }
            constexpr int FLAG_LAG = 8;
            if (k >= 8 + FLAG_LAG && k < 135) {
                asm volatile("s_waitcnt vmcnt(24)" ::: "memory"); static_assert(FLAG_LAG * 3 == 24, "vmcnt literal");
                const int kp = k - FLAG_LAG; const int lcp = dir ? 263 - kp : kp - 8;
                if (lane == 0) __hip_atomic_store(flg + lcp * 4 + w, 1u, __ATOMIC_RELAXED, __HIP_MEMORY_SCOPE_AGENT);
            } else if (k == 135) {
                VM_WAIT();
                if (lane == 0) {
#pragma unroll
                    for (int q = 0; q <= FLAG_LAG; ++q) { const int kp = 135 - q; const int lcp = dir ? 263 - kp : kp - 8; __hip_atomic_store(flg + lcp * 4 + w, 1u, __ATOMIC_RELAXED, __HIP_MEMORY_SCOPE_AGENT); }
                }
            }
            if (IS_A && k >= 136 + PANEL_LAG) {
                const int kd = k - PANEL_LAG; const int lcd = dir ? 263 - kd : kd - 8;
                if ((lcd & 7) == (dir ? 0 : 7)) {
                    asm volatile("s_waitcnt vmcnt(12)" ::: "memory"); static_assert(PANEL_LAG * 3 == 12, "vmcnt literal");
                    if (lane == 0) __hip_atomic_fetch_add(pdone + (b * 32 + (lcd >> 3)) * 4, 1u, __ATOMIC_RELAXED, __HIP_MEMORY_SCOPE_AGENT);
                }
            }
            SBAR();
        }
        if (IS_A) { VM_WAIT(); if (lane == 0) __hip_atomic_fetch_add(pdone + (b * 32 + (dir ? 0 : 31)) * 4, 1u, __ATOMIC_RELAXED, __HIP_MEMORY_SCOPE_AGENT); }
    }
#undef STEP_CHUNK
}

__device__ __forceinline__ void phase7(const Params& p) {
    const int tid = threadIdx.x, wid = tid >> 6, lane = tid & 63;
    const float* sso = (const float*)(p.ws + WS_SSO);
    for (int m0 = 2 * (blockIdx.x * 8 + wid); m0 < M_LAT; m0 += 2 * gridDim.x * 8) {
        f32x4 ov[2][8]; float sv[2];
#pragma unroll
        for (int rr = 0; rr < 2; ++rr) { const int m = m0 + rr; sv[rr] = (lane < 32) ? sso[(size_t)m * 32 + lane] : 0.f;
            const f32x4* o4 = (const f32x4*)(p.out + (size_t)m * D) + lane;
#pragma unroll
            for (int j = 0; j < 8; ++j) ov[rr][j] = o4[64 * j]; }
#pragma unroll
        for (int rr = 0; rr < 2; ++rr) { const int m = m0 + rr;
            const float rstd = rsqrtf(wave_sum(sv[rr]) * (1.0f / D) + EPS);
            f32x4* o4 = (f32x4*)(p.out + (size_t)m * D) + lane;
#pragma unroll
            for (int j = 0; j < 8; ++j) { const f32x4 g = *(const f32x4*)(p.final_g + 4 * (lane + 64 * j)); o4[64 * j] = ov[rr][j] * rstd * g; } }
    }
}


#define XB_TMO      128
#define XB_XCNT(j)  (256  + 64 * (j))
#define XB_XSUB(j)  (1280 + 64 * (j))
#define XB_XGEN(j)  (2304 + 64 * (j))
#define XB_TOP      3328
#define XB_TOPGEN   3392
#define XCD_BAR_WORDS 3456
#define XB_SPIN_CAP (1u << 18)
__device__ __forceinline__ unsigned xb_ld(unsigned* p)              { return __hip_atomic_load(p, __ATOMIC_RELAXED, __HIP_MEMORY_SCOPE_AGENT); }
__device__ __forceinline__ unsigned xb_add(unsigned* p, unsigned v) { return __hip_atomic_fetch_add(p, v, __ATOMIC_RELAXED, __HIP_MEMORY_SCOPE_AGENT); }
__device__ __forceinline__ unsigned xb_xcc_id() { return (unsigned)__builtin_amdgcn_s_getreg((3 << 11) | 20) & 0xFu; }
#define XB_SPIN(cond, bar) do { unsigned _sp = 0; while (cond) { __builtin_amdgcn_s_sleep(1); \
    if ((++_sp & 255u) == 0u) { if (xb_ld(&(bar)[XB_TMO])) break; if (_sp > XB_SPIN_CAP) { atomicAdd(&(bar)[XB_TMO], 1u); break; } } } } while (0)
struct XcdBarrier { unsigned* bar; unsigned x; volatile LAS unsigned* st; };
__device__ __forceinline__ XcdBarrier xcd_barrier_post(unsigned* bar, volatile LAS unsigned* st) {
    XcdBarrier b; b.bar = bar; b.x = xb_xcc_id(); b.st = st;
    if (threadIdx.x == 0) (void)xb_add(&bar[XB_XCNT(b.x)], 1u);
    return b;
}
__device__ __forceinline__ void xcd_barrier_complete(unsigned* bar, unsigned x, unsigned& nloc, unsigned& nx) {
    const unsigned G = gridDim.x * gridDim.y * gridDim.z;
    unsigned sum, cnt, mine, sp = 0u;
    for (;;) {
        sum = 0u; cnt = 0u; mine = 0u;
#pragma unroll
        for (unsigned j = 0; j < 16; ++j) { const unsigned c = xb_ld(&bar[XB_XCNT(j)]); sum += c; cnt += (c > 0u) ? 1u : 0u; mine = (j == x) ? c : mine; }
        if (sum == G) break;
        __builtin_amdgcn_s_sleep(1);
        if ((++sp & 255u) == 0u) { if (xb_ld(&bar[XB_TMO])) break; if (sp > XB_SPIN_CAP) { atomicAdd(&bar[XB_TMO], 1u); break; } }
    }
    nloc = mine > 0u ? mine : 1u; nx = cnt > 0u ? cnt : 1u;
}
__device__ __forceinline__ void xcd_barrier(const XcdBarrier& b) {
    asm volatile("s_waitcnt vmcnt(0)" ::: "memory");
    __syncthreads();
    if (threadIdx.x == 0) {
        unsigned* bar = b.bar;
        __builtin_amdgcn_s_waitcnt(0);
        unsigned nloc = b.st[0], nx = b.st[1];
        if (nloc == 0u) { xcd_barrier_complete(bar, b.x, nloc, nx); b.st[0] = nloc; b.st[1] = nx; }
        const unsigned old = xb_add(&bar[XB_XSUB(b.x)], 1u);
        const unsigned gen = old / nloc;
        if (old + 1u == (gen + 1u) * nloc) {
            __builtin_amdgcn_fence(__ATOMIC_RELEASE, "agent");
            asm volatile("s_waitcnt vmcnt(0)" ::: "memory");
            const unsigned og = xb_add(&bar[XB_TOP], 1u);
            const unsigned tg = og / nx;
            if (og + 1u == (tg + 1u) * nx) xb_add(&bar[XB_TOPGEN], 1u);
            else XB_SPIN(xb_ld(&bar[XB_TOPGEN]) == tg, bar);
            __builtin_amdgcn_fence(__ATOMIC_ACQUIRE, "agent");
            xb_add(&bar[XB_XGEN(b.x)], 1u);
            asm volatile("s_waitcnt vmcnt(0)" ::: "memory");
        } else {
            XB_SPIN(xb_ld(&bar[XB_XGEN(b.x)]) == gen, bar);
            __builtin_amdgcn_fence(__ATOMIC_ACQUIRE, "agent");
            asm volatile("s_waitcnt vmcnt(0)" ::: "memory");
        }
    }
    __syncthreads();
}

__global__ void __launch_bounds__(512, 2) fwd_megakernel(Params p) {
    extern __shared__ __attribute__((aligned(16))) unsigned char lds_raw[];
    LAS unsigned char* lds = (LAS unsigned char*)lds_raw;
    volatile LAS unsigned* bst = (volatile LAS unsigned*)(lds + LDS_BYTES - 16);
    if (threadIdx.x < 4) bst[threadIdx.x] = 0u;
    __syncthreads();
    const XcdBarrier xbar = xcd_barrier_post((unsigned*)(p.ws + WS_BAR), bst);
    const int lo = p.ph_lo, hi = p.ph_hi;
    const int G = gridDim.x, c = blockIdx.x;
    unsigned char* ws = p.ws;
#ifdef ONLY_PHASE
#define IN(k) ((k) == ONLY_PHASE && lo <= (k) && (k) < hi)
#else
#define IN(k) (lo <= (k) && (k) < hi)
#endif
#define SEAM(k) do { if (IN(k) && IN((k) + 1)) xcd_barrier(xbar); } while (0)
#ifndef DUP_PHASE
#define DUP_PHASE -1
#endif
#define REP(k) for (int rep_ = 0; rep_ < ((k) == DUP_PHASE ? 2 : 1); ++rep_)
    if (IN(0)) REP(0) phase0(p, lds);
    SEAM(0);
    if (IN(1)) REP(1) phase1(p);
    SEAM(1);
    if (IN(2)) REP(2) { SchedScan S{G, c, (const char*)(ws + WS_H), (const char*)(ws + WS_WTS)}; EpiScan E{ws, p.lb_logits};
        pg8::gemm_phase<EpiScan, SchedScan, false, true, false>(lds, S, E); }
    SEAM(2);
    if (IN(3)) REP(3) phase2b(p, lds);
    SEAM(3);
    if (IN(4)) {
        EpiGate E{ws, (u16*)p.out, (u16*)p.out + (size_t)M_LAT * 2048, p.onorm_a, p.onorm_b, (const unsigned*)(ws + WS_PDONE)};
        if (c < 64) {
            scan_unit<128, true>(p, lds, c >> 5, (c >> 1) & 15, 0, c & 1, c >> 1);
            unsigned* adone = (unsigned*)(ws + 256);
            __syncthreads();
            if (threadIdx.x == 0) __hip_atomic_fetch_add(adone, 1u, __ATOMIC_RELAXED, __HIP_MEMORY_SCOPE_AGENT);
            SchedHelp S{128 + c, 0, (const char*)(ws + WS_H), (const char*)(ws + WS_WTG)};
            pg8::gemm_phase<EpiGate, SchedHelp, true, false, true>(lds, S, E);
            if (threadIdx.x == 0) { unsigned spins = 0; while (__hip_atomic_load(adone, __ATOMIC_RELAXED, __HIP_MEMORY_SCOPE_AGENT) < 64u) { __builtin_amdgcn_s_sleep(8); if (++spins > (1u << 22)) break; } }
            __syncthreads();
            phase_wtp(p, lds, c, 64);
        } else if (c < 128) { const int u = c - 64; scan_unit<256, false>(p, lds, u >> 5, (u >> 3) & 3, (u >> 1) & 3, u & 1, 32 + (u >> 1)); }
        else { SchedHelp S{c - 128, 4, (const char*)(ws + WS_H), (const char*)(ws + WS_WTG)};
            pg8::gemm_phase<EpiGate, SchedHelp, true, false, true>(lds, S, E); }
    }
    SEAM(4);
    if (IN(5)) {
        SchedTiles S{G, c, NAG_SCAN, 16 - NAG_SCAN, (const char*)(ws + WS_H), (const char*)(ws + WS_WTG)};
        EpiGate E{ws, (u16*)p.out, (u16*)p.out + (size_t)M_LAT * 2048, p.onorm_a, p.onorm_b, (const unsigned*)(ws + WS_PDONE)};
        pg8::gemm_phase<EpiGate, SchedTiles, true, false, true>(lds, S, E); }
    SEAM(5);
    if (IN(6)) { SchedY S{G, c, (const char*)p.out, (const char*)p.out + (size_t)M_LAT * 2048 * 2, (const char*)(ws + WS_WTP)}; EpiY2 E{ws};
        pg8::gemm_phase<EpiY2, SchedY, true, false, true>(lds, S, E); }
    SEAM(6);
    if (IN(7)) REP(7) { SchedStd S{G, c, 8, (const char*)(ws + WS_Y), (const char*)(ws + WS_WTP) + (size_t)2 * 2048 * 4096, 0u};
        EpiOut E{p.x, p.out, (const float*)(ws + WS_MOD), (float*)(ws + WS_SSO)};
        pg8::gemm_phase<EpiOut, SchedStd, true, false, false>(lds, S, E); }
    SEAM(7);
    if (IN(8)) phase7(p);
#undef IN
#undef SEAM
}

#ifndef N_LAUNCHES
#define N_LAUNCHES 1
#endif
constexpr int N_PHASES = 9;

extern "C" void kernel_launch(void* const* d_in, const int* in_sizes, int n_in, void* d_out, int out_size, void* d_ws, size_t ws_size, hipStream_t stream) {
    static int grid = 0;
    if (grid == 0) {
        if (n_in != 17 || out_size != M_LAT * D || ws_size < WS_END) { fprintf(stderr, "kernel_launch: unexpected sizes (n_in %d out %d ws %zu need %zu)\n", n_in, out_size, ws_size, (size_t)WS_END); grid = -1; return; }
        int dev = 0, cus = 0, per_cu = 0;
        hipGetDevice(&dev);
        hipDeviceGetAttribute(&cus, hipDeviceAttributeMultiprocessorCount, dev);
        hipFuncSetAttribute((const void*)fwd_megakernel, hipFuncAttributeMaxDynamicSharedMemorySize, LDS_BYTES);
        hipOccupancyMaxActiveBlocksPerMultiprocessor(&per_cu, (const void*)fwd_megakernel, 512, LDS_BYTES);
        if (per_cu < 1) { fprintf(stderr, "kernel_launch: occupancy query reports %d blocks per CU\n", per_cu); grid = -1; return; }
        grid = cus;
    }
    if (grid < 0) return;
    Params p{};
    p.x = (const float*)d_in[0]; p.c = (const float*)d_in[1]; p.ctx = (const float*)d_in[2]; p.c_ctx = (const float*)d_in[3];
    p.w_ada = (const float*)d_in[4]; p.b_ada = (const float*)d_in[5]; p.norm_g = (const float*)d_in[6]; p.w_in = (const float*)d_in[7];
    p.lb_logits = (const float*)d_in[8]; p.gk_w = (const float*)d_in[9]; p.gk_b = (const float*)d_in[10]; p.onorm_a = (const float*)d_in[11];
    p.onorm_b = (const float*)d_in[12]; p.w_pa = (const float*)d_in[13]; p.w_pb = (const float*)d_in[14]; p.w_out = (const float*)d_in[15]; p.final_g = (const float*)d_in[16];
    p.out = (float*)d_out; p.ws = (unsigned char*)d_ws;
    (void)hipMemsetAsync((char*)d_ws + WS_BAR, 0, 16384, stream);
    const int per = (N_PHASES + N_LAUNCHES - 1) / N_LAUNCHES;
    for (int li = 0; li < N_LAUNCHES; ++li) {
        p.ph_lo = li * per; p.ph_hi = (li + 1) * per < N_PHASES ? (li + 1) * per : N_PHASES;
        if (p.ph_lo >= N_PHASES) break;
        void* args[] = {&p};
        hipError_t e = hipLaunchCooperativeKernel((const void*)fwd_megakernel, dim3(grid), dim3(512), args, LDS_BYTES, stream);
        if (e != hipSuccess) { fprintf(stderr, "cooperative launch failed: %s (grid %d)\n", hipGetErrorString(e), grid); break; }
    }
}
```

Before: 2.326 ms.

## Rebalance gate GEMM scheduling, drop two grid barriers, and use bf16 pre-norm output

Several changes land together. Some gate-GEMM tiles move into the tail of the scan-projection phase and into per-panel flag waits so that B-branch scans also signal panel completion. The seams after phase 0 and phase 4 are removed. The sum-of-squares layout changes to a tiled form, and the epilogues batch their loads before use. The output GEMM writes a bf16 pre-norm buffer that the final RMSNorm reads back, in place of fp32 output plus partial sums. The aim is to cut grid-wide barrier stalls, rebalance work across CUs and lower final-phase memory traffic. In exchange the final norm input drops from fp32 to bf16 precision, and dropping the barriers raises synchronisation and correctness risk.

```diff
diff --git a/kernel.hip b/kernel.hip
--- a/kernel.hip
+++ b/kernel.hip
@@ -24,6 +24,7 @@
 
 constexpr size_t WS_PDONE = 1024;
 constexpr size_t WS_BAR = 4096;
+constexpr size_t WS_MODCNT = WS_BAR + 16000;
 constexpr size_t WS_FLG = WS_BAR + 16384;
 constexpr size_t WS_MOD = WS_FLG + 64 * 256 * 4 * 4;
 constexpr size_t WS_SSO = WS_MOD + 3 * 6144 * 4;
@@ -80,16 +81,18 @@
 __device__ __forceinline__ int perm32(int rho) { const int n = rho >> 4, i = rho & 15; return 8 * (i >> 2) + 4 * n + (i & 3); }
 
 struct Unit { const char* A; const char* B; unsigned mode; unsigned hstepA; unsigned kstepA; int pm, pn; };
+template <unsigned MODES>
 __device__ __forceinline__ unsigned voffA_of(unsigned mode, int R, int C) {
-    if (mode == 0u) return (unsigned)(R * KD + C) * 2u;
-    if (mode == 1u) return (unsigned)(R * 64 * KD + C) * 2u;
-    if (mode == 2u) return (unsigned)((((R >> 5) * 64 + (C >> 5)) * 1024) + (R & 31) * 32 + (C & 31)) * 2u;
+    if ((MODES & 1u) && (mode == 0u || MODES == 1u)) return (unsigned)(R * KD + C) * 2u;
+    if ((MODES & 2u) && (mode == 1u || (MODES & ~3u) == 0u)) return (unsigned)(R * 64 * KD + C) * 2u;
+    if ((MODES & 4u) && (mode == 2u || (MODES & ~7u) == 0u)) return (unsigned)((((R >> 5) * 64 + (C >> 5)) * 1024) + (R & 31) * 32 + (C & 31)) * 2u;
     return (unsigned)((((R & 63) * 4 * 64 + (C >> 5)) * 1024) + (R >> 6) * 32 + (C & 31)) * 2u;
 }
 
 template <class Epi, class Sched, bool TRANS, bool PERM_A, bool PERM_B>
 __device__ __forceinline__ void gemm_phase(LAS unsigned char* lds, const Sched& S, const Epi& E) {
-    const int tid = threadIdx.x, wid = __builtin_amdgcn_readfirstlane(tid >> 6), lane = tid & 63, wr = wid >> 2, wc = wid & 3, fr = lane & 15, fq = lane >> 4;
+    int tid = threadIdx.x; asm volatile("" : "+v"(tid));
+    const int wid = __builtin_amdgcn_readfirstlane(tid >> 6), lane = tid & 63, wr = wid >> 2, wc = wid & 3, fr = lane & 15, fq = lane >> 4;
     int RaA[2], CA[2]; unsigned voffB[2];
 #pragma unroll
     for (int i = 0; i < 2; ++i) { int R, C; stage_rc(tid * 16 + i * 8192, R, C);
@@ -125,7 +128,7 @@
                 for (int n = 0; n < 2; ++n) acc[a][b][m][n] = (f32x4){0.f, 0.f, 0.f, 0.f};
     bf16x8 At[4][2], B0[2][2], B1[2][2];
     const char* cA = cur.A; const char* cB = cur.B;
-    unsigned vA[2] = {voffA_of(cur.mode, RaA[0], CA[0]), voffA_of(cur.mode, RaA[1], CA[1])};
+    unsigned vA[2] = {voffA_of<Sched::MODES>(cur.mode, RaA[0], CA[0]), voffA_of<Sched::MODES>(cur.mode, RaA[1], CA[1])};
     size_t hA = cur.hstepA, kA = cur.kstepA;
     PG8_STAGE(PG8_SB(0, 0), cB, voffB); PG8_STAGE(PG8_SA(0, 0), cA, vA); PG8_STAGE(PG8_SB(0, 1), cB + hstepB, voffB); PG8_STAGE(PG8_SA(0, 1), cA + hA, vA);
     if (wr == 1) PG8_BAR;
@@ -136,7 +139,7 @@
         const bool has_next = S.next(ui + 1, nxt);
         const char* nA = has_next ? nxt.A : cA; const char* nB = has_next ? nxt.B : cB;
         unsigned vN[2]; size_t hN, kN;
-        if (has_next) { vN[0] = voffA_of(nxt.mode, RaA[0], CA[0]); vN[1] = voffA_of(nxt.mode, RaA[1], CA[1]); hN = nxt.hstepA; kN = nxt.kstepA; } else { vN[0] = vA[0]; vN[1] = vA[1]; hN = hA; kN = kA; }
+        if (has_next) { vN[0] = voffA_of<Sched::MODES>(nxt.mode, RaA[0], CA[0]); vN[1] = voffA_of<Sched::MODES>(nxt.mode, RaA[1], CA[1]); hN = nxt.hstepA; kN = nxt.kstepA; } else { vN[0] = vA[0]; vN[1] = vA[1]; hN = hA; kN = kA; }
         for (int t = 0; t < NT; t += 2) {
             const bool last = (t == NT - 2);
             const char* a1 = cA + (size_t)(t + 1) * kA;
@@ -190,7 +193,7 @@
 
 typedef f32x4 AccT[2][2][4][2];
 
-struct SchedScan {
+struct SchedScan { static constexpr unsigned MODES = 3u;
     int G, c; const char* h; const char* wts;
     __device__ __forceinline__ bool next(int i, pg8::Unit& u) const {
         const int L = i * G + c;
@@ -206,7 +209,7 @@
         return true;
     }
 };
-struct SchedStd {
+struct SchedStd { static constexpr unsigned MODES = 1u;
     int G, c, nN; const char* A; const char* B; unsigned mode;
     __device__ __forceinline__ bool next(int i, pg8::Unit& u) const {
         const int L = i * G + c;
@@ -273,9 +276,9 @@
     __device__ __forceinline__ void operator()(const AccT& acc, const pg8::Unit& u, int wr, int wc, int fr, int fq) const {
         const int pn = u.pn;
         const int row0 = u.pm * 256 + wr * 64 + fr;
-        if (pn < 8 || pn >= 24) {
+        if (pn < 16 || pn >= 24) {
             unsigned spins = 0;
-            while (__hip_atomic_load(pdone + u.pm * 4, __ATOMIC_RELAXED, __HIP_MEMORY_SCOPE_AGENT) < 64u) { __builtin_amdgcn_s_sleep(8); if (++spins > (1u << 22)) break; }
+            while (__hip_atomic_load(pdone + ((pn >= 8 && pn < 16 ? 64 : 0) + u.pm) * 4, __ATOMIC_RELAXED, __HIP_MEMORY_SCOPE_AGENT) < 64u) { __builtin_amdgcn_s_sleep(8); if (++spins > (1u << 22)) break; }
             __builtin_amdgcn_fence(__ATOMIC_ACQUIRE, "agent");
         }
         if (pn >= 16) {
@@ -299,62 +302,81 @@
 #pragma unroll
             for (int bj = 0; bj < 2; ++bj) { g[bj][0] = *(const f32x4*)(gain + col0 + bj * 128); g[bj][1] = *(const f32x4*)(gain + col0 + bj * 128 + 4); }
 #pragma unroll
-            for (int ai = 0; ai < 2; ++ai)
+            for (int ai = 0; ai < 2; ++ai) {
+                float rstd[4][2]; u16* rowp[4]; u32x4 ov[4][2];
 #pragma unroll
                 for (int m = 0; m < 4; ++m) {
                     const int row = row0 + ai * 128 + m * 16;
-                    float rstd[2];
                     if (isA) {
 #pragma unroll
-                        for (int bj = 0; bj < 2; ++bj) { const f32x4 s = *(const f32x4*)(SS + (size_t)row * 64 + (pl * 2 + bj) * 4); rstd[bj] = rsqrtf(((s[0] + s[1]) + (s[2] + s[3])) * (1.0f / 128.0f) + EPS); }
+                        for (int bj = 0; bj < 2; ++bj) {
+                            float t = SS[((size_t)(row >> 5) * 64 + (pl * 2 + bj) * 4 + fq) * 32 + (row & 31)];
+                            t += __shfl_xor(t, 16); t += __shfl_xor(t, 32); rstd[m][bj] = rsqrtf(t * (1.0f / 128.0f) + EPS); }
                     } else {
-                        const float* sp = SS + (size_t)row * 64 + (pl >> 1) * 16; float t = 0.f;
-#pragma unroll
-                        for (int k = 0; k < 4; ++k) { const f32x4 s = *(const f32x4*)(sp + 4 * k); t += (s[0] + s[1]) + (s[2] + s[3]); }
-                        rstd[0] = rstd[1] = rsqrtf(t * (1.0f / 512.0f) + EPS);
+                        const int ps = (u.pm & 31) * 256 + (row & 255);
+                        const float* sp = SS + ((size_t)((u.pm >> 5) * 256 + (ps >> 5)) * 64 + (pl >> 1) * 16 + 4 * fq) * 32 + (ps & 31); float t = 0.f;
+#pragma unroll
+                        for (int k = 0; k < 4; ++k) t += sp[32 * k];
+                        t += __shfl_xor(t, 16); t += __shfl_xor(t, 32);
+                        rstd[m][0] = rstd[m][1] = rsqrtf(t * (1.0f / 512.0f) + EPS);
                     }
                     size_t tb;
                     if (isA) tb = ((size_t)(row >> 5) * 64) * 1024 + (size_t)(row & 31) * 32;
-                    else { const int bb = row >> 13, t = row & 8191, ps = (t & 63) * 128 + (t >> 6); tb = ((size_t)(bb * 256 + (ps >> 5)) * 64) * 1024 + (size_t)(ps & 31) * 32; }
-                    u16* rowp = O + tb + (size_t)(col0 >> 5) * 1024 + (col0 & 31);
+                    else { const int bb = u.pm >> 5, ps = (u.pm & 31) * 256 + (row & 255); tb = ((size_t)(bb * 256 + (ps >> 5)) * 64) * 1024 + (size_t)(ps & 31) * 32; }
+                    rowp[m] = O + tb + (size_t)(col0 >> 5) * 1024 + (col0 & 31);
+                }
+#pragma unroll
+                for (int m = 0; m < 4; ++m)
+#pragma unroll
+                    for (int bj = 0; bj < 2; ++bj) ov[m][bj] = *(const u32x4*)(rowp[m] + bj * 4 * 1024);
+#pragma unroll
+                for (int m = 0; m < 4; ++m)
 #pragma unroll
                     for (int bj = 0; bj < 2; ++bj) {
-                        const u32x4 ov = *(const u32x4*)(rowp + bj * 4 * 1024);
+                        const u32x4 o4 = ov[m][bj];
                         const f32x4 a0 = acc[ai][bj][m][0], a1 = acc[ai][bj][m][1];
-                        float o[8] = {bf_lo(ov.x), bf_hi(ov.x), bf_lo(ov.y), bf_hi(ov.y), bf_lo(ov.z), bf_hi(ov.z), bf_lo(ov.w), bf_hi(ov.w)};
+                        float o[8] = {bf_lo(o4.x), bf_hi(o4.x), bf_lo(o4.y), bf_hi(o4.y), bf_lo(o4.z), bf_hi(o4.z), bf_lo(o4.w), bf_hi(o4.w)};
                         float gt[8] = {a0[0], a0[1], a0[2], a0[3], a1[0], a1[1], a1[2], a1[3]};
                         float gg[8] = {g[bj][0][0], g[bj][0][1], g[bj][0][2], g[bj][0][3], g[bj][1][0], g[bj][1][1], g[bj][1][2], g[bj][1][3]};
 #pragma unroll
-                        for (int e = 0; e < 8; ++e) o[e] = (o[e] * rstd[bj] * gg[e]) * (gt[e] * sigmoidf_(gt[e]));
+                        for (int e = 0; e < 8; ++e) o[e] = (o[e] * rstd[m][bj] * gg[e]) * (gt[e] * sigmoidf_(gt[e]));
                         u32x4 w; w.x = pk_bf16(o[0], o[1]); w.y = pk_bf16(o[2], o[3]); w.z = pk_bf16(o[4], o[5]); w.w = pk_bf16(o[6], o[7]);
-                        *(u32x4*)(rowp + bj * 4 * 1024) = w;
+                        *(u32x4*)(rowp[m] + bj * 4 * 1024) = w;
                     }
-                }
+            }
         }
     }
 };
-constexpr int NAG_SCAN = 8;
 constexpr int NH_SHARED = 7;
-struct SchedHelp {
+constexpr int NMA_EARLY = 13 * 256 - (64 * 49 + 2 * 37);
+struct SchedOne { static constexpr unsigned MODES = 1u;
+    int L; const char* A; const char* B;
+    __device__ __forceinline__ bool next(int i, pg8::Unit& u) const {
+        if (i > 0) return false;
+        u.pm = L & 63; u.pn = 16 + (L >> 6); u.A = A + (size_t)u.pm * 256 * 4096; u.B = B + (size_t)u.pn * 256 * 4096; u.mode = 0u; u.hstepA = 128u * 4096u; u.kstepA = 128u;
+        return true;
+    }
+};
+struct SchedHelp { static constexpr unsigned MODES = 1u;
     int id; int n_first; const char* A; const char* B;
     __device__ __forceinline__ bool next(int i, pg8::Unit& u) const {
         int pm, tile;
-        if (i < n_first) { const int L = i * 128 + id; pm = L & 63; tile = 16 + (L >> 6); }
+        if (i < n_first) { const int L = id < 128 ? NMA_EARLY + i * 128 + id : NMA_EARLY + 3 * 128 + (id - 128); pm = L & 63; tile = 16 + (L >> 6); }
         else { int L;
             if (id < 128) { if (i - n_first >= NH_SHARED) return false; L = (i - n_first) * 128 + id; }
-            else { L = 128 * NH_SHARED + i * 64 + (id - 128); if (L >= 1024) return false; }
-            const int r = L >> 6, q = L & 63, ti = q >> 2, bb = q & 1, side = (q >> 1) & 1;
+            else { L = 128 * NH_SHARED + (i - n_first) * 64 + (id - 128); if (L >= 1024) return false; }
+            const int r = L >> 6, q = L & 63, ti = (q >> 2) ^ (((i - n_first) & 1) << 3), bb = q & 1, side = (q >> 1) & 1;
             pm = bb * 32 + (side ? 16 + r : 15 - r); tile = ti < 8 ? ti : 24 + (ti - 8); }
         u.pm = pm; u.pn = tile; u.A = A + (size_t)pm * 256 * 4096; u.B = B + (size_t)tile * 256 * 4096; u.mode = 0u; u.hstepA = 128u * 4096u; u.kstepA = 128u;
         return true;
     }
 };
-struct SchedTiles {
-    int G, c, tile0, nT; const char* A; const char* B;
+struct SchedBG { static constexpr unsigned MODES = 2u;
+    int G, c; const char* A; const char* B;
     __device__ __forceinline__ bool next(int i, pg8::Unit& u) const {
         const int L = i * G + c;
-        if (L >= 64 * nT) return false;
-        u.pm = L & 63; u.pn = tile0 + (L >> 6); u.A = A + (size_t)u.pm * 256 * 4096; u.B = B + (size_t)u.pn * 256 * 4096; u.mode = 0u; u.hstepA = 128u * 4096u; u.kstepA = 128u;
+        if (L >= 512) return false;
+        u.pm = L & 63; u.pn = 8 + (L >> 6); u.A = A + (size_t)((u.pm >> 5) * 8192 + 2 * (u.pm & 31)) * 4096; u.B = B + (size_t)u.pn * 256 * 4096; u.mode = 1u; u.hstepA = 4096u; u.kstepA = 128u;
         return true;
     }
 };
@@ -365,24 +387,29 @@
         const u16* MG = (const u16*)(ws + (SECOND ? WS_MGB : WS_MGA)); u16* Y = (u16*)(ws + WS_Y);
         const int row0 = u.pm * 256 + wr * 64 + fr, col0 = u.pn * 256 + wc * 32 + 8 * fq;
 #pragma unroll
-        for (int ai = 0; ai < 2; ++ai)
-#pragma unroll
-            for (int m = 0; m < 4; ++m) { const int row = row0 + ai * 128 + m * 16;
+        for (int ai = 0; ai < 2; ++ai) {
+            u32x4 mv[4][2], yv[4][2];
+#pragma unroll
+            for (int m = 0; m < 4; ++m) { const size_t off = (size_t)(row0 + ai * 128 + m * 16) * 2048 + col0;
+#pragma unroll
+                for (int bj = 0; bj < 2; ++bj) { mv[m][bj] = *(const u32x4*)(MG + off + bj * 128); if (SECOND) yv[m][bj] = *(const u32x4*)(Y + off + bj * 128); } }
+#pragma unroll
+            for (int m = 0; m < 4; ++m) { const size_t off = (size_t)(row0 + ai * 128 + m * 16) * 2048 + col0;
 #pragma unroll
                 for (int bj = 0; bj < 2; ++bj) {
-                    const u32x4 mv = *(const u32x4*)(MG + (size_t)row * 2048 + col0 + bj * 128);
+                    const u32x4 g4 = mv[m][bj];
                     const f32x4 a0 = acc[ai][bj][m][0], a1 = acc[ai][bj][m][1];
-                    float o[8] = {a0[0] * bf_lo(mv.x), a0[1] * bf_hi(mv.x), a0[2] * bf_lo(mv.y), a0[3] * bf_hi(mv.y), a1[0] * bf_lo(mv.z), a1[1] * bf_hi(mv.z), a1[2] * bf_lo(mv.w), a1[3] * bf_hi(mv.w)};
-                    u16* yp = Y + (size_t)row * 2048 + col0 + bj * 128;
-                    if (SECOND) { const u32x4 yv = *(const u32x4*)yp;
-                        o[0] += bf_lo(yv.x); o[1] += bf_hi(yv.x); o[2] += bf_lo(yv.y); o[3] += bf_hi(yv.y); o[4] += bf_lo(yv.z); o[5] += bf_hi(yv.z); o[6] += bf_lo(yv.w); o[7] += bf_hi(yv.w); }
+                    float o[8] = {a0[0] * bf_lo(g4.x), a0[1] * bf_hi(g4.x), a0[2] * bf_lo(g4.y), a0[3] * bf_hi(g4.y), a1[0] * bf_lo(g4.z), a1[1] * bf_hi(g4.z), a1[2] * bf_lo(g4.w), a1[3] * bf_hi(g4.w)};
+                    if (SECOND) { const u32x4 y4 = yv[m][bj];
+                        o[0] += bf_lo(y4.x); o[1] += bf_hi(y4.x); o[2] += bf_lo(y4.y); o[3] += bf_hi(y4.y); o[4] += bf_lo(y4.z); o[5] += bf_hi(y4.z); o[6] += bf_lo(y4.w); o[7] += bf_hi(y4.w); }
                     u32x4 w; w.x = pk_bf16(o[0], o[1]); w.y = pk_bf16(o[2], o[3]); w.z = pk_bf16(o[4], o[5]); w.w = pk_bf16(o[6], o[7]);
-                    *(u32x4*)yp = w;
+                    *(u32x4*)(Y + off + bj * 128) = w;
                 } }
+        }
     }
 };
 
-struct SchedY {
+struct SchedY { static constexpr unsigned MODES = 12u;
     int G, c; const char* OA; const char* OB; const char* WP;
     __device__ __forceinline__ bool next(int i, pg8::Unit& u) const {
         const int L = (i >> 1) * G + c;
@@ -403,15 +430,15 @@
 };
 
 struct EpiOut {
-    const float* x; float* out; const float* mod; float* sso;
+    const float* x; u16* pre; const float* mod; float* sso;
     __device__ __forceinline__ void operator()(const AccT& acc, const pg8::Unit& u, int wr, int wc, int fr, int fq) const {
-        const int row0 = u.pm * 256 + wr * 64 + fr, col0 = u.pn * 256 + wc * 32 + 4 * fq;
+        const int row0 = u.pm * 256 + wr * 64 + fr, col0 = u.pn * 256 + wc * 32 + 8 * fq;
         const float* gate = mod + (size_t)(u.pm >> 5) * 6144 + 4096;
         f32x4 gv[2][2];
 #pragma unroll
         for (int bj = 0; bj < 2; ++bj)
 #pragma unroll
-            for (int n = 0; n < 2; ++n) gv[bj][n] = *(const f32x4*)(gate + col0 + bj * 128 + n * 16);
+            for (int n = 0; n < 2; ++n) gv[bj][n] = *(const f32x4*)(gate + col0 + bj * 128 + n * 4);
 #pragma unroll
         for (int ai = 0; ai < 2; ++ai)
 #pragma unroll
@@ -422,16 +449,14 @@
 #pragma unroll
                     for (int bj = 0; bj < 2; ++bj)
 #pragma unroll
-                        for (int n = 0; n < 2; ++n) xv[mm][bj][n] = *(const f32x4*)(x + off + bj * 128 + n * 16); }
-#pragma unroll
-                for (int mm = 0; mm < 2; ++mm) { const int m = 2 * mh + mm; const int row = row0 + ai * 128 + m * 16; const size_t off = (size_t)row * 2048 + col0; float s = 0.f;
-#pragma unroll
-                    for (int bj = 0; bj < 2; ++bj)
-#pragma unroll
-                        for (int n = 0; n < 2; ++n) { const f32x4 o = xv[mm][bj][n] + gv[bj][n] * acc[ai][bj][m][n];
-                            *(f32x4*)(out + off + bj * 128 + n * 16) = o; s += (o[0] * o[0] + o[1] * o[1]) + (o[2] * o[2] + o[3] * o[3]); }
-                    s += __shfl_xor(s, 16); s += __shfl_xor(s, 32);
-                    if (fq == 0) sso[(size_t)row * 32 + u.pn * 4 + wc] = s; }
+                        for (int n = 0; n < 2; ++n) xv[mm][bj][n] = *(const f32x4*)(x + off + bj * 128 + n * 4); }
+#pragma unroll
+                for (int mm = 0; mm < 2; ++mm) { const int m = 2 * mh + mm; const int row = row0 + ai * 128 + m * 16; const size_t off = (size_t)row * 2048 + col0;
+#pragma unroll
+                    for (int bj = 0; bj < 2; ++bj) {
+                        const f32x4 o0 = xv[mm][bj][0] + gv[bj][0] * acc[ai][bj][m][0], o1 = xv[mm][bj][1] + gv[bj][1] * acc[ai][bj][m][1];
+                        u32x4 w; w.x = pk_bf16(o0[0], o0[1]); w.y = pk_bf16(o0[2], o0[3]); w.z = pk_bf16(o1[0], o1[1]); w.w = pk_bf16(o1[2], o1[3]);
+                        *(u32x4*)(pre + off + bj * 128) = w; } }
             }
     }
 };
@@ -472,6 +497,7 @@
             for (int k = 0; k < 64; ++k) s += red[(k * 8 + g4) * 12 + v * 4 + e];
             ((float*)(ws + WS_MOD))[v * 6144 + blockIdx.x * 32 + cc] = s + p.b_ada[blockIdx.x * 32 + cc]; }
         __syncthreads();
+        if (tid == 0) { __builtin_amdgcn_fence(__ATOMIC_RELEASE, "agent"); __hip_atomic_fetch_add((unsigned*)(ws + WS_MODCNT), 1u, __ATOMIC_RELAXED, __HIP_MEMORY_SCOPE_AGENT); }
     }
     LAS float* scr = (LAS float*)(lds + 65536 + wid * 8448);
     const int gw = blockIdx.x * 8 + wid, NGW = gridDim.x * 8;
@@ -511,87 +537,103 @@
     const float* mod = (const float*)(p.ws + WS_MOD);
     u16* H = (u16*)(p.ws + WS_H);
     for (int i = blockIdx.x * 512 + tid; i < 64 * 256 * 4; i += gridDim.x * 512) ((unsigned*)(p.ws + WS_FLG))[i] = 0u;
-    if (blockIdx.x == 0 && tid < 64) ((unsigned*)(p.ws + WS_PDONE))[tid * 4] = 0u;
+    if (blockIdx.x == 0 && tid < 128) ((unsigned*)(p.ws + WS_PDONE))[tid * 4] = 0u;
     if (blockIdx.x == 0 && tid == 64) *(unsigned*)(p.ws + 256) = 0u;
+    if (tid == 0) { unsigned spins = 0; while (__hip_atomic_load((unsigned*)(p.ws + WS_MODCNT), __ATOMIC_RELAXED, __HIP_MEMORY_SCOPE_AGENT) < 192u) { __builtin_amdgcn_s_sleep(8); if (++spins > (1u << 22)) break; } }
+    __syncthreads();
+    __builtin_amdgcn_fence(__ATOMIC_ACQUIRE, "agent");
+    f32x4 g[4][2];
+#pragma unroll
+    for (int j = 0; j < 4; ++j) { const int col = 8 * (lane + 64 * j); g[j][0] = *(const f32x4*)(p.norm_g + col); g[j][1] = *(const f32x4*)(p.norm_g + col + 4); }
     for (int m0 = 2 * (blockIdx.x * 8 + wid); m0 < M_ALL; m0 += 2 * gridDim.x * 8) {
-        f32x4 xv[2][8]; float ss[2] = {0.f, 0.f};
+        f32x4 xv[2][4][2]; float ss[2] = {0.f, 0.f};
 #pragma unroll
         for (int rr = 0; rr < 2; ++rr) { const int m = m0 + rr;
             const float* src = (m < M_LAT) ? p.x + (size_t)m * D : p.ctx + (size_t)(m - M_LAT) * D;
-            const f32x4* s4 = (const f32x4*)src + lane;
-#pragma unroll
-            for (int j = 0; j < 8; ++j) xv[rr][j] = s4[64 * j]; }
+#pragma unroll
+            for (int j = 0; j < 4; ++j) { const f32x4* s4 = (const f32x4*)(src + 8 * (lane + 64 * j)); xv[rr][j][0] = s4[0]; xv[rr][j][1] = s4[1]; } }
+        const int v = (m0 < M_LAT) ? (m0 >> 13) : 2;
+        f32x4 sc[4][2], sh[4][2];
+#pragma unroll
+        for (int j = 0; j < 4; ++j) { const int col = 8 * (lane + 64 * j);
+#pragma unroll
+            for (int e = 0; e < 2; ++e) { sh[j][e] = *(const f32x4*)(mod + v * 6144 + col + 4 * e); sc[j][e] = *(const f32x4*)(mod + v * 6144 + 2048 + col + 4 * e) + 1.0f; } }
 #pragma unroll
         for (int rr = 0; rr < 2; ++rr)
 #pragma unroll
-            for (int j = 0; j < 8; ++j) ss[rr] += (xv[rr][j][0] * xv[rr][j][0] + xv[rr][j][1] * xv[rr][j][1]) + (xv[rr][j][2] * xv[rr][j][2] + xv[rr][j][3] * xv[rr][j][3]);
+            for (int j = 0; j < 4; ++j)
+#pragma unroll
+                for (int e = 0; e < 2; ++e) { const f32x4 t = xv[rr][j][e]; ss[rr] += (t[0] * t[0] + t[1] * t[1]) + (t[2] * t[2] + t[3] * t[3]); }
 #pragma unroll
         for (int rr = 0; rr < 2; ++rr) { const int m = m0 + rr;
-            const int v = (m < M_LAT) ? (m >> 13) : 2;
             const float rstd = rsqrtf(wave_sum(ss[rr]) * (1.0f / D) + EPS);
-            u32x2* o8 = (u32x2*)(H + (size_t)m * D) + lane;
-#pragma unroll
-            for (int j = 0; j < 8; ++j) { const int col = 4 * (lane + 64 * j);
-                const f32x4 g = *(const f32x4*)(p.norm_g + col), sh = *(const f32x4*)(mod + v * 6144 + col), sc = *(const f32x4*)(mod + v * 6144 + 2048 + col);
-                const f32x4 y = (xv[rr][j] * rstd * g) * (sc + 1.0f) + sh;
-                o8[64 * j] = (u32x2){pk_bf16(y[0], y[1]), pk_bf16(y[2], y[3])}; } }
-    }
-}
-
-__device__ __forceinline__ void phase2b(const Params& p, LAS unsigned char* lds) {
-    const int tid = threadIdx.x;
+#pragma unroll
+            for (int j = 0; j < 4; ++j) {
+                const f32x4 y0 = (xv[rr][j][0] * rstd * g[j][0]) * sc[j][0] + sh[j][0], y1 = (xv[rr][j][1] * rstd * g[j][1]) * sc[j][1] + sh[j][1];
+                *(u32x4*)(H + (size_t)m * D + 8 * (lane + 64 * j)) = (u32x4){pk_bf16(y0[0], y0[1]), pk_bf16(y0[2], y0[3]), pk_bf16(y1[0], y1[1]), pk_bf16(y1[2], y1[3])}; } }
+    }
+}
+
+template <int DIRC>
+__device__ __forceinline__ void phase2b_dir(const Params& p, LAS float* wl, int hh, int h, int l31) {
+    constexpr int d = DIRC;
     const float* R = (const float*)(p.ws + WS_R);
     u16* LFB = (u16*)(p.ws + WS_LFB);
-    LAS float* rs = (LAS float*)lds;
-    float w[2][2][16], bias[2][2];
-#pragma unroll
-    for (int d = 0; d < 2; ++d)
-#pragma unroll
-        for (int cc = 0; cc < 2; ++cc) { bias[d][cc] = p.gk_b[d * 1024 + cc * 512 + tid];
-#pragma unroll
-            for (int r = 0; r < 16; ++r) w[d][cc][r] = p.gk_w[(size_t)(d * 16 + r) * 1024 + cc * 512 + tid]; }
-    int buf = 0;
-    for (int chunk = blockIdx.x; chunk < NCHUNK; chunk += gridDim.x, buf ^= 1) {
-        LAS float* rb = rs + buf * 1024;
-        { const f32x2 v = *(const f32x2*)(R + (size_t)chunk * 1024 + 2 * tid); *(LAS f32x2*)(rb + 2 * tid) = v; }
-        __syncthreads();
-#pragma unroll
-        for (int d = 0; d < 2; ++d)
-        {
-            float run[2] = {0.f, 0.f};
 #pragma unroll 1
-            for (int t8i = 0; t8i < 4; ++t8i) {
-                const int t8 = d ? 3 - t8i : t8i;
-                float z[2][8];
-#pragma unroll
-                for (int cc = 0; cc < 2; ++cc)
-#pragma unroll
-                    for (int e = 0; e < 8; ++e) z[cc][e] = bias[d][cc];
-#pragma unroll
-                for (int r = 0; r < 16; ++r) {
-                    LAS float* ra = rb + (d * 16 + r) * 32 + t8 * 8; asm volatile("" : "+v"(ra));
-                    const f32x4 r0 = *(const LAS f32x4*)ra, r1 = *(const LAS f32x4*)(ra + 4);
-#pragma unroll
-                    for (int cc = 0; cc < 2; ++cc) { const float ww = w[d][cc][r];
-#pragma unroll
-                        for (int e = 0; e < 4; ++e) { z[cc][e] = __builtin_fmaf(r0[e], ww, z[cc][e]); z[cc][4 + e] = __builtin_fmaf(r1[e], ww, z[cc][4 + e]); } }
-                }
-#pragma unroll
-                for (int cc = 0; cc < 2; ++cc) {
-                    float zz[8];
-#pragma unroll
-                    for (int e = 0; e < 8; ++e) zz[e] = z[cc][e];
-#pragma unroll
-                    for (int e = 0; e < 8; ++e) { const float a = fabsf(zz[e]); zz[e] = (fminf(zz[e], 0.f) - __logf(1.0f + __expf(-a))) * (0.0625f * 1.4426950408889634f); }
-#pragma unroll
-                    for (int e_ = 0; e_ < 8; ++e_) { const int e = d ? 7 - e_ : e_; run[cc] += zz[e]; zz[e] = run[cc]; }
-                    u32x4 o; o.x = pk_f16(zz[0], zz[1]); o.y = pk_f16(zz[2], zz[3]); o.z = pk_f16(zz[4], zz[5]); o.w = pk_f16(zz[6], zz[7]);
-                    const int ch = cc * 512 + tid, chs = (ch & ~255) | ((ch & 1) << 7) | ((ch & 255) >> 1);
-                    *(u32x4*)(LFB + ((((size_t)d * NCHUNK + chunk) * 4 + t8) * 1024 + chs) * 8) = o;
-                }
+    for (int item = blockIdx.x; item < 2 * NCHUNK; item += gridDim.x) {
+        const int chunk = item >> 1, j0 = 4 * (item & 1);
+        float areg[8];
+#pragma unroll
+        for (int kk = 0; kk < 8; ++kk) areg[kk] = R[(size_t)chunk * 1024 + (d * 16 + 2 * kk + h) * 32 + l31];
+#pragma unroll 2
+        for (int j = j0; j < j0 + 4; ++j) {
+            const int c = hh * 256 + 32 * j + l31;
+            const float bias = wl[32 * 1024 + d * 1024 + c];
+            float wv[8];
+#pragma unroll
+            for (int kk = 0; kk < 8; ++kk) wv[kk] = wl[(d * 16 + 2 * kk + h) * 1024 + c];
+            f32x16 z;
+#pragma unroll
+            for (int r = 0; r < 16; ++r) z[r] = bias;
+#pragma unroll
+            for (int kk = 0; kk < 8; ++kk) z = __builtin_amdgcn_mfma_f32_32x32x2f32(areg[kk], wv[kk], z, 0, 0, 0);
+            float lf[16];
+#pragma unroll
+            for (int r = 0; r < 16; ++r) { const float v = z[r] * 1.4426950408889634f;
+                lf[r] = (fminf(v, 0.f) - __builtin_amdgcn_logf(1.0f + __builtin_amdgcn_exp2f(-fabsf(v)))) * 0.0625f; }
+            float own[4];
+#pragma unroll
+            for (int g = 0; g < 4; ++g) {
+                if (d == 0) { lf[4 * g + 1] += lf[4 * g]; lf[4 * g + 2] += lf[4 * g + 1]; lf[4 * g + 3] += lf[4 * g + 2]; own[g] = lf[4 * g + 3]; }
+                else { lf[4 * g + 2] += lf[4 * g + 3]; lf[4 * g + 1] += lf[4 * g + 2]; lf[4 * g] += lf[4 * g + 1]; own[g] = lf[4 * g]; }
+            }
+            float oth[4];
+#pragma unroll
+            for (int g = 0; g < 4; ++g) oth[g] = __shfl_xor(own[g], 32);
+            float base = 0.f;
+#pragma unroll
+            for (int g_ = 0; g_ < 4; ++g_) { constexpr int dd = d; const int g = dd ? 3 - g_ : g_;
+                const float off = base + ((d == 0) ? (h ? oth[g] : 0.f) : (h ? 0.f : oth[g]));
+#pragma unroll
+                for (int e = 0; e < 4; ++e) lf[4 * g + e] += off;
+                base += own[g] + oth[g]; }
+            const int chs = (c & ~255) | ((c & 1) << 7) | ((c & 255) >> 1);
+#pragma unroll
+            for (int g = 0; g < 4; ++g) {
+                u32x2 o; o.x = pk_f16(lf[4 * g], lf[4 * g + 1]); o.y = pk_f16(lf[4 * g + 2], lf[4 * g + 3]);
+                *(u32x2*)(LFB + ((((size_t)d * NCHUNK + chunk) * 4 + g) * 1024 + chs) * 8 + 4 * h) = o;
             }
         }
     }
+}
+__device__ __forceinline__ void phase2b(const Params& p, LAS unsigned char* lds) {
+    const int tid = threadIdx.x, wid = __builtin_amdgcn_readfirstlane(tid >> 6), lane = tid & 63, h = lane >> 5, l31 = lane & 31;
+    LAS float* wl = (LAS float*)lds;
+#pragma unroll 4
+    for (int i = tid; i < 32 * 1024 / 4; i += 512) *(LAS f32x4*)(wl + 4 * i) = *(const f32x4*)(p.gk_w + 4 * i);
+    *(LAS f32x4*)(wl + 32 * 1024 + 4 * tid) = *(const f32x4*)(p.gk_b + 4 * tid);
+    __syncthreads();
+    if (wid & 1) phase2b_dir<1>(p, wl, wid >> 1, h, l31); else phase2b_dir<0>(p, wl, wid >> 1, h, l31);
     __syncthreads();
 }
 
@@ -701,18 +743,24 @@
     } else {
         const int cp = 32 * pw + l31, th = h;
         const int col = ptid & 127, thv = ptid >> 7;
-#define LOAD_B(LF, QW, KW, VW, kk) do { const int kl_ = (kk) < 264 ? (kk) : 263; STEP_CHUNK(kl_, ic, lc, cidx); (void)lc; (void)ic; \
-            const size_t eo = (((size_t)cidx * 4 + 2 * th) * 1024 + hh * 256 + cp) * 8; const size_t evv = (((size_t)cidx * 4 + 2 * thv) * 2048 + hh * 512 + quarter * 128 + col) * 8; \
-            GLD128(LF[0][0], LFg + eo); GLD128(LF[0][1], LFg + eo + 1024 * 8); GLD128(LF[1][0], LFg + eo + 128 * 8); GLD128(LF[1][1], LFg + eo + 128 * 8 + 1024 * 8); \
-            GLD128(KW[0][0], Kg + eo); GLD128(KW[0][1], Kg + eo + 1024 * 8); GLD128(KW[1][0], Kg + eo + 128 * 8); GLD128(KW[1][1], Kg + eo + 128 * 8 + 1024 * 8); \
-            GLD128(QW[0][0], Qg + eo); GLD128(QW[0][1], Qg + eo + 1024 * 8); GLD128(QW[1][0], Qg + eo + 128 * 8); GLD128(QW[1][1], Qg + eo + 128 * 8 + 1024 * 8); \
-            GLD128(VW[0], Vg + evv); GLD128(VW[1], Vg + evv + 2048 * 8); } while (0)
-#define PROC_B(LF, QW, KW, VW, kk, PC, PN) do { \
+#define EO_B(kk, eo_, evv_) const int kl_##eo_ = (kk) < 264 ? (kk) : 263; STEP_CHUNK(kl_##eo_, ic_##eo_, lc_##eo_, cidx_##eo_); (void)lc_##eo_; (void)ic_##eo_; \
+            const size_t eo_ = (((size_t)cidx_##eo_ * 4 + 2 * th) * 1024 + hh * 256 + cp) * 8; const size_t evv_ = (((size_t)cidx_##eo_ * 4 + 2 * thv) * 2048 + hh * 512 + quarter * 128 + col) * 8; (void)evv_;
+#define LDQ_B(LF, QW, KW, eo_, j, n) do { \
+            if ((n) == 0) GLD128(LF[0][j], LFg + eo_ + (j) * 1024 * 8); else if ((n) == 1) GLD128(LF[1][j], LFg + eo_ + 128 * 8 + (j) * 1024 * 8); \
+            else if ((n) == 2) GLD128(KW[0][j], Kg + eo_ + (j) * 1024 * 8); else if ((n) == 3) GLD128(KW[1][j], Kg + eo_ + 128 * 8 + (j) * 1024 * 8); \
+            else if ((n) == 4) GLD128(QW[0][j], Qg + eo_ + (j) * 1024 * 8); else GLD128(QW[1][j], Qg + eo_ + 128 * 8 + (j) * 1024 * 8); } while (0)
+#define LDV_B(VW, evv_) do { GLD128(VW[0], Vg + evv_); GLD128(VW[1], Vg + evv_ + 2048 * 8); } while (0)
+#define PROC_B(LF, QW, KW, VW, LFY, QWY, KWY, kk, PC, PN) do { \
             BUF_PTRS(kk) \
             PD_FIRST(kk, PC); \
             PD_ISSUE((kk) + 1, PN); \
-            asm volatile("s_waitcnt vmcnt(18)" : "+v"(LF[0][0]), "+v"(LF[0][1]), "+v"(LF[1][0]), "+v"(LF[1][1]), "+v"(KW[0][0]), "+v"(KW[0][1]), "+v"(KW[1][0]), "+v"(KW[1][1]), \
-                         "+v"(QW[0][0]), "+v"(QW[0][1]), "+v"(QW[1][0]), "+v"(QW[1][1]), "+v"(VW[0]), "+v"(VW[1]));     \
+            asm volatile("s_waitcnt vmcnt(8)" : "+v"(LF[0][0]), "+v"(LF[0][1]), "+v"(LF[1][0]), "+v"(LF[1][1]), "+v"(KW[0][0]), "+v"(KW[0][1]), "+v"(KW[1][0]), "+v"(KW[1][1]), \
+                         "+v"(QW[0][0]), "+v"(QW[0][1]), "+v"(QW[1][0]), "+v"(QW[1][1]), "+v"(VW[0]), "+v"(VW[1]), "+v"(PC[0]), "+v"(PC[1])); \
+            PD_STORE(PC); \
+            *(LAS u32x4*)(VT + col * RSTR + thv * 32) = VW[0]; \
+            *(LAS u32x4*)(VT + col * RSTR + thv * 32 + 16) = VW[1]; \
+            EO_B((kk) + 1, eo1, evv1) EO_B((kk) + 2, eo2, evv2) \
+            LDV_B(VW, evv2); \
             const bool tail = dir ? (th == 0) : (th == 1); \
             unsigned kst0[8], kst1[8]; float dd0 = 0.f, dd1 = 0.f; \
             float en0, in0, en1, in1;     \
@@ -729,27 +777,38 @@
                 *(LAS unsigned*)(KS + i * QSTR + cp * 4) = pk_bf16(ka, kb); \
                 if (it & 1) { kst0[it >> 1] = pk_bf16(kap, ka); kst1[it >> 1] = pk_bf16(kbp, kb); } \
                 kap = ka; kbp = kb; \
+                if (it < 6) LDQ_B(LFY, QWY, KWY, eo1, 1, it); \
+                else if (it >= 8 && it < 14) LDQ_B(LF, QW, KW, eo2, 0, it - 8); \
             } \
             if (tail) { *(LAS f32x2*)(DD + 2 * cp) = (f32x2){dd0, dd1}; } \
             *(LAS u32x4*)(KST + (2 * cp) * RSTR + th * 32) = (u32x4){kst0[0], kst0[1], kst0[2], kst0[3]}; \
             *(LAS u32x4*)(KST + (2 * cp) * RSTR + th * 32 + 16) = (u32x4){kst0[4], kst0[5], kst0[6], kst0[7]}; \
             *(LAS u32x4*)(KST + (2 * cp + 1) * RSTR + th * 32) = (u32x4){kst1[0], kst1[1], kst1[2], kst1[3]}; \
             *(LAS u32x4*)(KST + (2 * cp + 1) * RSTR + th * 32 + 16) = (u32x4){kst1[4], kst1[5], kst1[6], kst1[7]}; \
-            *(LAS u32x4*)(VT + col * RSTR + thv * 32) = VW[0]; \
-            *(LAS u32x4*)(VT + col * RSTR + thv * 32 + 16) = VW[1]; \
-            asm volatile("s_waitcnt vmcnt(16)" : "+v"(PC[0]), "+v"(PC[1]));     \
-            PD_STORE(PC); \
         } while (0)
         static_assert(NS == 14 || IS_A, "wait counts");
         u32x4 lf0[2][2], q0_[2][2], k0_[2][2], v0_[2], lf1[2][2], q1_[2][2], k1_[2][2], v1_[2]; u32x4 pe[2], po[2];
-        LOAD_B(lf0, q0_, k0_, v0_, 0); PD_ISSUE(0, pe); LOAD_B(lf1, q1_, k1_, v1_, 1);
+        {
+            EO_B(0, eoa, evva) EO_B(1, eob, evvb)
+            LDV_B(v0_, evva);
+#pragma unroll
+            for (int n = 0; n < 6; ++n) LDQ_B(lf0, q0_, k0_, eoa, 0, n);
+            PD_ISSUE(0, pe);
+            LDV_B(v1_, evvb);
+#pragma unroll
+            for (int n = 0; n < 6; ++n) LDQ_B(lf0, q0_, k0_, eoa, 1, n);
+#pragma unroll
+            for (int n = 0; n < 6; ++n) LDQ_B(lf1, q1_, k1_, eob, 0, n);
+        }
 #pragma unroll 1
         for (int k = 0; k < 264; k += 2) {
-            PROC_B(lf0, q0_, k0_, v0_, k, pe, po); LOAD_B(lf0, q0_, k0_, v0_, k + 2); SBAR();
-            PROC_B(lf1, q1_, k1_, v1_, k + 1, po, pe); LOAD_B(lf1, q1_, k1_, v1_, k + 3); SBAR();
+            PROC_B(lf0, q0_, k0_, v0_, lf1, q1_, k1_, k, pe, po); SBAR();
+            PROC_B(lf1, q1_, k1_, v1_, lf0, q0_, k0_, k + 1, po, pe); SBAR();
         }
         asm volatile("s_waitcnt vmcnt(0)" ::: "memory");
-#undef LOAD_B
+#undef EO_B
+#undef LDQ_B
+#undef LDV_B
 #undef PROC_B
     }
 #undef WAITV
@@ -864,11 +923,11 @@
                 for (int j = 0; j < 2; ++j) {
                     const u32x4 tv = *(const LAS u32x4*)(buf + OFF_PD + (w * 32 + 16 * j + (lane >> 2)) * RSTR + (lane & 3) * 16);
                     u16* dst = otile + j * 512 + lane * 8;
-                    if (fin && !IS_A) *(u32x4*)dst = tv;
-                    else asm volatile("global_store_dwordx4 %0, %1, off sc1\n\ts_nop 1" :: "v"(dst), "v"(tv) : "memory");
+                    asm volatile("global_store_dwordx4 %0, %1, off sc1\n\ts_nop 1" :: "v"(dst), "v"(tv) : "memory");
                 }
                 if (fin) { ss += __shfl_xor(ss, 32);
-                    if (h == 0) { float* sp = SSg + (size_t)row * 64 + sspart; if (IS_A) asm volatile("global_store_dword %0, %1, off sc1" :: "v"(sp), "v"(ss) : "memory"); else *sp = ss; } }
+                    if (h == 0) { float* sp = SSg + ((size_t)(b * 256 + lc) * 64 + sspart) * 32 + l31; (void)row;
+                        asm volatile("global_store_dword %0, %1, off sc1" :: "v"(sp), "v"(ss) : "memory"); } }
             }
             {
                 bf16x8 vf[2];
@@ -911,16 +970,16 @@
                     for (int q = 0; q <= FLAG_LAG; ++q) { const int kp = 135 - q; const int lcp = dir ? 263 - kp : kp - 8; __hip_atomic_store(flg + lcp * 4 + w, 1u, __ATOMIC_RELAXED, __HIP_MEMORY_SCOPE_AGENT); }
                 }
             }
-            if (IS_A && k >= 136 + PANEL_LAG) {
+            if (k >= 136 + PANEL_LAG) {
                 const int kd = k - PANEL_LAG; const int lcd = dir ? 263 - kd : kd - 8;
                 if ((lcd & 7) == (dir ? 0 : 7)) {
                     asm volatile("s_waitcnt vmcnt(12)" ::: "memory"); static_assert(PANEL_LAG * 3 == 12, "vmcnt literal");
-                    if (lane == 0) __hip_atomic_fetch_add(pdone + (b * 32 + (lcd >> 3)) * 4, 1u, __ATOMIC_RELAXED, __HIP_MEMORY_SCOPE_AGENT);
+                    if (lane == 0) __hip_atomic_fetch_add(pdone + ((IS_A ? 0 : 64) + b * 32 + (lcd >> 3)) * 4, 1u, __ATOMIC_RELAXED, __HIP_MEMORY_SCOPE_AGENT);
                 }
             }
             SBAR();
         }
-        if (IS_A) { VM_WAIT(); if (lane == 0) __hip_atomic_fetch_add(pdone + (b * 32 + (dir ? 0 : 31)) * 4, 1u, __ATOMIC_RELAXED, __HIP_MEMORY_SCOPE_AGENT); }
+        { VM_WAIT(); if (lane == 0) __hip_atomic_fetch_add(pdone + ((IS_A ? 0 : 64) + b * 32 + (dir ? 0 : 31)) * 4, 1u, __ATOMIC_RELAXED, __HIP_MEMORY_SCOPE_AGENT); }
     }
 #undef STEP_CHUNK
 }
@@ -928,19 +987,28 @@
 __device__ __forceinline__ void phase7(const Params& p) {
     const int tid = threadIdx.x, wid = tid >> 6, lane = tid & 63;
     const float* sso = (const float*)(p.ws + WS_SSO);
-    for (int m0 = 2 * (blockIdx.x * 8 + wid); m0 < M_LAT; m0 += 2 * gridDim.x * 8) {
-        f32x4 ov[2][8]; float sv[2];
-#pragma unroll
-        for (int rr = 0; rr < 2; ++rr) { const int m = m0 + rr; sv[rr] = (lane < 32) ? sso[(size_t)m * 32 + lane] : 0.f;
-            const f32x4* o4 = (const f32x4*)(p.out + (size_t)m * D) + lane;
-#pragma unroll
-            for (int j = 0; j < 8; ++j) ov[rr][j] = o4[64 * j]; }
+    const u16* pre = (const u16*)(p.ws + WS_MGA);
+    const int xq = blockIdx.x >> 3, xc = blockIdx.x & 7;
+    f32x4 fg[8];
+#pragma unroll
+    for (int j = 0; j < 8; ++j) fg[j] = *(const f32x4*)(p.final_g + 4 * (lane + 64 * j));
+    for (int it = 0; it < 4; ++it) {
+        const int lr = it * 512 + xq * 16 + wid * 2, m0 = (xc + 8 * (lr >> 8)) * 256 + (lr & 255);
+        u32x2 pv[2][8]; float sv[2];
+#pragma unroll
+        for (int rr = 0; rr < 2; ++rr) { const int m = m0 + rr; sv[rr] = 0.f;
+            const u32x2* p2 = (const u32x2*)(pre + (size_t)m * D) + lane;
+#pragma unroll
+            for (int j = 0; j < 8; ++j) pv[rr][j] = p2[64 * j]; }
 #pragma unroll
         for (int rr = 0; rr < 2; ++rr) { const int m = m0 + rr;
+#pragma unroll
+            for (int j = 0; j < 8; ++j) { const u32x2 w = pv[rr][j]; const float a = bf_lo(w.x), b2 = bf_hi(w.x), c2 = bf_lo(w.y), d2 = bf_hi(w.y); sv[rr] += (a * a + b2 * b2) + (c2 * c2 + d2 * d2); }
             const float rstd = rsqrtf(wave_sum(sv[rr]) * (1.0f / D) + EPS);
-            f32x4* o4 = (f32x4*)(p.out + (size_t)m * D) + lane;
-#pragma unroll
-            for (int j = 0; j < 8; ++j) { const f32x4 g = *(const f32x4*)(p.final_g + 4 * (lane + 64 * j)); o4[64 * j] = ov[rr][j] * rstd * g; } }
+#pragma unroll
+            for (int j = 0; j < 8; ++j) { const u32x2 w = pv[rr][j];
+                const f32x4 a0 = {bf_lo(w.x), bf_hi(w.x), bf_lo(w.y), bf_hi(w.y)};
+                *(f32x4*)(p.out + (size_t)m * D + 4 * (lane + 64 * j)) = a0 * rstd * fg[j]; } }
     }
 }
 
@@ -1027,11 +1095,14 @@
 #endif
 #define REP(k) for (int rep_ = 0; rep_ < ((k) == DUP_PHASE ? 2 : 1); ++rep_)
     if (IN(0)) REP(0) phase0(p, lds);
-    SEAM(0);
     if (IN(1)) REP(1) phase1(p);
     SEAM(1);
     if (IN(2)) REP(2) { SchedScan S{G, c, (const char*)(ws + WS_H), (const char*)(ws + WS_WTS)}; EpiScan E{ws, p.lb_logits};
-        pg8::gemm_phase<EpiScan, SchedScan, false, true, false>(lds, S, E); }
+        pg8::gemm_phase<EpiScan, SchedScan, false, true, false>(lds, S, E);
+        if (c >= 256 - NMA_EARLY) {
+            SchedOne S1{c - (256 - NMA_EARLY), (const char*)(ws + WS_H), (const char*)(ws + WS_WTG)};
+            EpiGate E1{ws, (u16*)p.out, (u16*)p.out + (size_t)M_LAT * 2048, p.onorm_a, p.onorm_b, (const unsigned*)(ws + WS_PDONE)};
+            pg8::gemm_phase<EpiGate, SchedOne, true, false, true>(lds, S1, E1); } }
     SEAM(2);
     if (IN(3)) REP(3) phase2b(p, lds);
     SEAM(3);
@@ -1042,27 +1113,27 @@
             unsigned* adone = (unsigned*)(ws + 256);
             __syncthreads();
             if (threadIdx.x == 0) __hip_atomic_fetch_add(adone, 1u, __ATOMIC_RELAXED, __HIP_MEMORY_SCOPE_AGENT);
-            SchedHelp S{128 + c, 0, (const char*)(ws + WS_H), (const char*)(ws + WS_WTG)};
+            constexpr int NMA_A = 512 - NMA_EARLY - 3 * 128;
+            SchedHelp S{128 + c, c < NMA_A ? 1 : 0, (const char*)(ws + WS_H), (const char*)(ws + WS_WTG)};
             pg8::gemm_phase<EpiGate, SchedHelp, true, false, true>(lds, S, E);
             if (threadIdx.x == 0) { unsigned spins = 0; while (__hip_atomic_load(adone, __ATOMIC_RELAXED, __HIP_MEMORY_SCOPE_AGENT) < 64u) { __builtin_amdgcn_s_sleep(8); if (++spins > (1u << 22)) break; } }
             __syncthreads();
-            phase_wtp(p, lds, c, 64);
-        } else if (c < 128) { const int u = c - 64; scan_unit<256, false>(p, lds, u >> 5, (u >> 3) & 3, (u >> 1) & 3, u & 1, 32 + (u >> 1)); }
-        else { SchedHelp S{c - 128, 4, (const char*)(ws + WS_H), (const char*)(ws + WS_WTG)};
+            if (c >= NMA_A) phase_wtp(p, lds, c - NMA_A, 64 - NMA_A);
+        } else if (c < 128) { const int u = c - 64; scan_unit<256, false>(p, lds, u >> 5, (u >> 1) & 3, (u >> 3) & 3, u & 1, 32 + (u >> 1)); __syncthreads(); }
+        else { SchedHelp S{c - 128, 3, (const char*)(ws + WS_H), (const char*)(ws + WS_WTG)};
             pg8::gemm_phase<EpiGate, SchedHelp, true, false, true>(lds, S, E); }
     }
-    SEAM(4);
     if (IN(5)) {
-        SchedTiles S{G, c, NAG_SCAN, 16 - NAG_SCAN, (const char*)(ws + WS_H), (const char*)(ws + WS_WTG)};
+        SchedBG S{G, c, (const char*)(ws + WS_H), (const char*)(ws + WS_WTG)};
         EpiGate E{ws, (u16*)p.out, (u16*)p.out + (size_t)M_LAT * 2048, p.onorm_a, p.onorm_b, (const unsigned*)(ws + WS_PDONE)};
-        pg8::gemm_phase<EpiGate, SchedTiles, true, false, true>(lds, S, E); }
+        pg8::gemm_phase<EpiGate, SchedBG, true, false, true>(lds, S, E); }
     SEAM(5);
     if (IN(6)) { SchedY S{G, c, (const char*)p.out, (const char*)p.out + (size_t)M_LAT * 2048 * 2, (const char*)(ws + WS_WTP)}; EpiY2 E{ws};
         pg8::gemm_phase<EpiY2, SchedY, true, false, true>(lds, S, E); }
     SEAM(6);
     if (IN(7)) REP(7) { SchedStd S{G, c, 8, (const char*)(ws + WS_Y), (const char*)(ws + WS_WTP) + (size_t)2 * 2048 * 4096, 0u};
-        EpiOut E{p.x, p.out, (const float*)(ws + WS_MOD), (float*)(ws + WS_SSO)};
-        pg8::gemm_phase<EpiOut, SchedStd, true, false, false>(lds, S, E); }
+        EpiOut E{p.x, (u16*)(ws + WS_MGA), (const float*)(ws + WS_MOD), (float*)(ws + WS_SSO)};
+        pg8::gemm_phase<EpiOut, SchedStd, true, false, true>(lds, S, E); }
     SEAM(7);
     if (IN(8)) phase7(p);
 #undef IN
```

New measurement: 2.151 ms, median of 3. -7.5%, faster.
